# Kernel optimization log

Hardware: AMD Instinct MI355X
Metric: run time of the kernel (lower is better)

Reference implementation:

```python
"""Hybrid decoder layer with parallel head groups (Hymba-style), conditioned via adaLN.

Inputs:
  x : (BATCH, SEQ, D_MODEL) float32 residual stream
  c : (BATCH, D_MODEL) float32 per-sequence conditioning vector
  plus per-layer parameters stacked on a leading DEPTH axis.
Output:
  (BATCH, SEQ, D_MODEL) float32

Per layer:
  mixing sub-layer: RMSNorm -> adaLN shift/scale -> one combined input projection whose
  columns are split into an RG-LRU head group (Griffin recurrent block) and an RWKV-7
  time-mixing head group; both run causally over all positions; outputs are concatenated
  over head groups and sent through one output projection; adaLN-gated residual add.
  channel sub-layer: RMSNorm -> adaLN shift/scale -> SwiGLU -> adaLN-gated residual add.
Final RMSNorm.
"""
import jax, jax.numpy as jnp
from jax import lax
import numpy as np

D_MODEL = 2048
BATCH = 4
SEQ = 2048
DEPTH = 1

D_MIX = D_MODEL
D_LRU = D_MIX // 2
D_RWKV = D_MIX - D_LRU
LRU_HEADS = 4
LRU_HEAD_DIM = D_LRU // LRU_HEADS
CONV_WIDTH = 4
LRU_C = 8.0
RWKV_HEAD_DIM = 64
RWKV_HEADS = D_RWKV // RWKV_HEAD_DIM
W_LORA = 64
A_LORA = 64
G_LORA = 160
RWKV_PROJ_W = 3 * D_RWKV + W_LORA + A_LORA + G_LORA
IN_W = 2 * D_LRU + RWKV_PROJ_W
D_FF = -(-8 * D_MODEL // (3 * 256)) * 256
N_MOD = 6
RMS_EPS = 1e-6
GN_EPS = 64e-5
L2_EPS = 1e-12


_IN_SPLITS = [D_LRU, 2 * D_LRU]
_RWKV_SPLITS = [int(s) for s in np.cumsum([D_RWKV, D_RWKV, D_RWKV, W_LORA, A_LORA])]


def rms_norm(x, g):
    xf = x.astype(jnp.float32)
    y = xf * lax.rsqrt(jnp.mean(xf * xf, axis=-1, keepdims=True) + RMS_EPS)
    return (y * g.astype(jnp.float32)).astype(x.dtype)


def modulate(h, shift, scale):
    return h * (1.0 + scale[:, None, :]) + shift[:, None, :]


def shift_prev(p):
    return jnp.pad(p[:, :-1], ((0, 0), (1, 0), (0, 0)))


def causal_depthwise_conv(u, w, b):
    S = u.shape[1]
    up = jnp.pad(u, ((0, 0), (CONV_WIDTH - 1, 0), (0, 0)))
    y = b
    for k in range(CONV_WIDTH):
        y = y + up[:, k:k + S] * w[k]
    return y


def _linear_scan_combine(c1, c2):
    a1, b1 = c1
    a2, b2 = c2
    return a1 * a2, a2 * b1 + b2


def rg_lru(u, wa, ba, wx, bx, lam):
    B, S, _ = u.shape
    uf = u.astype(jnp.float32)
    uh = uf.reshape(B, S, LRU_HEADS, LRU_HEAD_DIM)
    r = jax.nn.sigmoid(jnp.einsum('bshi,hij->bshj', uh, wa.astype(jnp.float32)).reshape(B, S, D_LRU) + ba)
    i = jax.nn.sigmoid(jnp.einsum('bshi,hij->bshj', uh, wx.astype(jnp.float32)).reshape(B, S, D_LRU) + bx)
    log_a = -LRU_C * r * jax.nn.softplus(-lam.astype(jnp.float32))
    a = jnp.exp(log_a)
    mult = jnp.sqrt(1.0 - jnp.exp(2.0 * log_a))
    is_first = (jnp.arange(S) == 0)[None, :, None]
    mult = jnp.where(is_first, 1.0, mult)
    b = mult * (i * uf)
    _, h = lax.associative_scan(_linear_scan_combine, (a, b), axis=1)
    return h.astype(u.dtype)


def rwkv7_recurrence(r, log_decay, k, v, kk, a):
    B, S, H, N = r.shape
    decay = jnp.exp(log_decay)

    def step(state, inp):
        r_t, d_t, k_t, v_t, kk_t, a_t = inp
        sa = jnp.einsum('bhvk,bhk->bhv', state, -kk_t)
        state = (state * d_t[:, :, None, :]
                 + sa[..., None] * (kk_t * a_t)[:, :, None, :]
                 + v_t[..., None] * k_t[:, :, None, :])
        y_t = jnp.einsum('bhvk,bhk->bhv', state, r_t)
        return state, y_t

    xs = tuple(jnp.moveaxis(t, 1, 0) for t in (r, decay, k, v, kk, a))
    s0 = jnp.zeros((B, H, N, N), jnp.float32)
    _, y = lax.scan(step, s0, xs)
    return jnp.moveaxis(y, 0, 1)


def rwkv7_mix(p, mu, w0, w2, a0, a2, g2, k_k, k_a, r_k, ln_g, ln_b):
    B, S, _ = p.shape
    dt = p.dtype
    p = p + (shift_prev(p) - p) * mu
    r, k, v, wl, al, gl = jnp.split(p, _RWKV_SPLITS, axis=-1)
    w = -jax.nn.softplus(-(w0 + jnp.tanh(wl) @ w2)) - 0.5
    log_decay = -jnp.exp(w.astype(jnp.float32))
    a = jax.nn.sigmoid(a0 + al @ a2)
    g = jax.nn.sigmoid(gl) @ g2
    hs = (B, S, RWKV_HEADS, RWKV_HEAD_DIM)
    kk = (k * k_k).astype(jnp.float32).reshape(hs)
    kk = kk / jnp.maximum(jnp.linalg.norm(kk, axis=-1, keepdims=True), L2_EPS)
    k = k * (1.0 + (a - 1.0) * k_a)
    rf = r.astype(jnp.float32).reshape(hs)
    kf = k.astype(jnp.float32).reshape(hs)
    vf = v.astype(jnp.float32).reshape(hs)
    af = a.astype(jnp.float32).reshape(hs)
    y = rwkv7_recurrence(rf, log_decay.reshape(hs), kf, vf, kk, af)
    mean = jnp.mean(y, axis=-1, keepdims=True)
    var = jnp.mean(jnp.square(y - mean), axis=-1, keepdims=True)
    y = ((y - mean) * lax.rsqrt(var + GN_EPS)).reshape(B, S, D_RWKV)
    y = y * ln_g.astype(jnp.float32) + ln_b.astype(jnp.float32)
    bonus = jnp.sum(rf * kf * r_k.astype(jnp.float32), axis=-1, keepdims=True) * vf
    y = y + bonus.reshape(B, S, D_RWKV)
    return (y * g.astype(jnp.float32)).astype(dt)


def setup_inputs(seed: int = 0) -> dict:
    key = jax.random.key(seed)
    ks = iter(jax.random.split(key, 32))
    nrm = lambda shape, s: jax.random.normal(next(ks), shape, jnp.float32) * s
    L = DEPTH
    u = jax.random.uniform(next(ks), (L, D_LRU), jnp.float32, 0.9, 0.999)
    base = u ** (1.0 / LRU_C)
    lru_lambda = jnp.log(base) - jnp.log1p(-base)
    return {
        "x": nrm((BATCH, SEQ, D_MODEL), 1.0),
        "c": nrm((BATCH, D_MODEL), 1.0),
        "w_ada": nrm((L, D_MODEL, N_MOD * D_MODEL), 0.5 * D_MODEL ** -0.5),
        "b_ada": nrm((L, N_MOD * D_MODEL), 0.02),
        "norm_mix_g": 1.0 + nrm((L, D_MODEL), 0.02),
        "w_in": nrm((L, D_MODEL, IN_W), D_MODEL ** -0.5),
        "conv_w": nrm((L, CONV_WIDTH, D_LRU), CONV_WIDTH ** -0.5),
        "conv_b": nrm((L, D_LRU), 0.01),
        "lru_wa": nrm((L, LRU_HEADS, LRU_HEAD_DIM, LRU_HEAD_DIM), LRU_HEAD_DIM ** -0.5),
        "lru_ba": nrm((L, D_LRU), 0.01),
        "lru_wx": nrm((L, LRU_HEADS, LRU_HEAD_DIM, LRU_HEAD_DIM), LRU_HEAD_DIM ** -0.5),
        "lru_bx": nrm((L, D_LRU), 0.01),
        "lru_lambda": lru_lambda,
        "rwkv_mu": jax.random.uniform(next(ks), (L, RWKV_PROJ_W), jnp.float32),
        "rwkv_w0": jax.random.uniform(next(ks), (L, D_RWKV), jnp.float32, -6.5, -1.5),
        "rwkv_w2": nrm((L, W_LORA, D_RWKV), W_LORA ** -0.5),
        "rwkv_a0": nrm((L, D_RWKV), 0.5),
        "rwkv_a2": nrm((L, A_LORA, D_RWKV), A_LORA ** -0.5),
        "rwkv_g2": nrm((L, G_LORA, D_RWKV), G_LORA ** -0.5),
        "rwkv_k_k": 0.85 + nrm((L, D_RWKV), 0.05),
        "rwkv_k_a": 1.0 + nrm((L, D_RWKV), 0.05),
        "rwkv_r_k": nrm((L, RWKV_HEADS, RWKV_HEAD_DIM), 0.1),
        "rwkv_ln_g": 1.0 + nrm((L, D_RWKV), 0.02),
        "rwkv_ln_b": nrm((L, D_RWKV), 0.01),
        "w_out": nrm((L, D_MIX, D_MODEL), D_MIX ** -0.5),
        "norm_ffn_g": 1.0 + nrm((L, D_MODEL), 0.02),
        "w_gu": nrm((L, D_MODEL, 2 * D_FF), D_MODEL ** -0.5),
        "w_down": nrm((L, D_FF, D_MODEL), D_FF ** -0.5),
        "final_norm_g": 1.0 + nrm((D_MODEL,), 0.02),
    }


def reference(x, c, w_ada, b_ada, norm_mix_g, w_in, conv_w, conv_b, lru_wa, lru_ba,
              lru_wx, lru_bx, lru_lambda, rwkv_mu, rwkv_w0, rwkv_w2, rwkv_a0, rwkv_a2,
              rwkv_g2, rwkv_k_k, rwkv_k_a, rwkv_r_k, rwkv_ln_g, rwkv_ln_b, w_out,
              norm_ffn_g, w_gu, w_down, final_norm_g):
    c_act = jax.nn.silu(c)
    for l in range(DEPTH):
        mod = c_act @ w_ada[l] + b_ada[l]
        sh_m, sc_m, g_m, sh_f, sc_f, g_f = jnp.split(mod, N_MOD, axis=-1)

        h = modulate(rms_norm(x, norm_mix_g[l]), sh_m, sc_m)
        p = h @ w_in[l]
        p_lru, p_gate, p_rwkv = jnp.split(p, _IN_SPLITS, axis=-1)
        u = causal_depthwise_conv(p_lru, conv_w[l], conv_b[l])
        y_a = rg_lru(u, lru_wa[l], lru_ba[l], lru_wx[l], lru_bx[l], lru_lambda[l]) * jax.nn.gelu(p_gate)
        y_b = rwkv7_mix(p_rwkv, rwkv_mu[l], rwkv_w0[l], rwkv_w2[l], rwkv_a0[l], rwkv_a2[l],
                        rwkv_g2[l], rwkv_k_k[l], rwkv_k_a[l], rwkv_r_k[l], rwkv_ln_g[l], rwkv_ln_b[l])
        mix = jnp.concatenate([y_a, y_b], axis=-1) @ w_out[l]
        x = x + g_m[:, None, :] * mix

        h = modulate(rms_norm(x, norm_ffn_g[l]), sh_f, sc_f)
        gate, up = jnp.split(h @ w_gu[l], 2, axis=-1)
        x = x + g_f[:, None, :] * ((jax.nn.silu(gate) * up) @ w_down[l])
    return rms_norm(x, final_norm_g)
```

## Files before the change

kernel.hip:

```cpp
#include <hip/hip_runtime.h>
#include <cstdio>
#include <cstdint>

#ifndef MK_N_LAUNCHES
#define MK_N_LAUNCHES 1
#endif

namespace pg8 {
#define PG8_LAS __attribute__((address_space(3)))
typedef unsigned short bf16_t;
typedef short bf16x8 __attribute__((ext_vector_type(8)));
typedef float f32x4 __attribute__((ext_vector_type(4)));
typedef float f32x2 __attribute__((ext_vector_type(2)));
typedef unsigned u32x4 __attribute__((ext_vector_type(4)));
typedef unsigned u32x2 __attribute__((ext_vector_type(2)));
constexpr int BM = 256, BK = 64, HALF = 128, HTB = HALF * BK * 2, STAGE_BYTES = 8 * HTB, NXCD = 8, WGM = 8;

__host__ __device__ __forceinline__ int lds_byte(int r, int c) { const int st = (r >> 4) * 2 + (c >> 5), rr = r & 15, cc = c & 31, ob = rr * 64 + cc * 2; return st * 1024 + (ob ^ (((ob >> 9) & 1) << 5)); }
__host__ __device__ __forceinline__ void stage_rc(int b, int& R, int& C) { const int st = b / 1024, sb = b % 1024, swz = sb ^ (((sb >> 9) & 1) << 5); R = (st >> 1) * 16 + swz / 64; C = (st & 1) * 32 + (swz % 64) / 2; }
__host__ __device__ __forceinline__ int perm32(int rho) { const int n = rho >> 4, i = rho & 15; return 8 * (i >> 2) + 4 * n + (i & 3); }

struct Unit { int pm, pn, z; };
struct Gemm { const bf16_t* A; const bf16_t* Bt; int lda, ldb, K; long zA, zB; };

struct StaticOrder {
    int nM, nN, nwg, G, c;
    __host__ __device__ void init(int M, int N, int G_, int c_) { nM = M / BM; nN = N / BM; nwg = nM * nN; G = G_; c = c_; }
    __host__ __device__ bool next(int i, Unit& u) const {
        const long L = (long)i * G + c; if (L >= nwg) return false;
        int wgid = (int)L; { const int q = nwg / NXCD, r = nwg % NXCD, xcd = wgid % NXCD, off = wgid / NXCD; wgid = (xcd < r ? xcd * (q + 1) : r * (q + 1) + (xcd - r) * q) + off; }
        const int nig = WGM * nN, gid = wgid / nig, fm = gid * WGM, gsz = (nM - fm) < WGM ? (nM - fm) : WGM;
        u.pm = fm + ((wgid % nig) % gsz); u.pn = (wgid % nig) / gsz; u.z = 0; return true;
    }
};
struct LruOrder {
    int G, c;
    __host__ __device__ bool next(int i, Unit& u) const { const int L = i * G + c; if (L >= 256) return false; u.z = L >> 6; u.pm = (L & 63) >> 1; u.pn = L & 1; return true; }
};

__device__ __forceinline__ unsigned cvt_pk_bf16(float lo, float hi) { unsigned r; asm volatile("v_cvt_pk_bf16_f32 %0, %1, %2" : "=v"(r) : "v"(lo), "v"(hi)); return r; }
__device__ __forceinline__ float fast_sigmoid(float x) { return __builtin_amdgcn_rcpf(1.0f + __builtin_amdgcn_exp2f(-1.44269504089f * x)); }
__device__ __forceinline__ float gelu_tanh(float x) { const float t = x + 0.044715f * x * x * x; return x * __builtin_amdgcn_rcpf(1.0f + __builtin_amdgcn_exp2f(-2.30220819814f * t)); }
__device__ __forceinline__ float bf_lo(unsigned w) { return __uint_as_float(w << 16); }
__device__ __forceinline__ float bf_hi(unsigned w) { return __uint_as_float(w & 0xffff0000u); }

struct EpiP {
    static constexpr bool PERM = true;
    bf16_t* O; int ldc;
    __device__ __forceinline__ void operator()(f32x4 (&acc)[2][2][4][2], const Unit& u, int wr, int wc, int fr, int fq) const {
        const int row0 = u.pm * BM + wr * 64 + fr, col0 = u.pn * BM + wc * 32 + 8 * fq;
        const bool gel = (u.pn >= 4 && u.pn < 8);
#pragma unroll
        for (int ai = 0; ai < 2; ++ai)
#pragma unroll
            for (int m = 0; m < 4; ++m) { bf16_t* rowp = O + (size_t)(row0 + ai * HALF + m * 16) * ldc + col0;
#pragma unroll
                for (int bj = 0; bj < 2; ++bj) { f32x4 v0 = acc[ai][bj][m][0], v1 = acc[ai][bj][m][1];
                    if (gel) {
#pragma unroll
                        for (int i = 0; i < 4; ++i) { v0[i] = gelu_tanh(v0[i]); v1[i] = gelu_tanh(v1[i]); } }
                    u32x4 w; w.x = cvt_pk_bf16(v0[0], v0[1]); w.y = cvt_pk_bf16(v0[2], v0[3]); w.z = cvt_pk_bf16(v1[0], v1[1]); w.w = cvt_pk_bf16(v1[2], v1[3]);
                    *(u32x4*)(rowp + bj * HALF) = w; } }
    }
};
struct EpiRes {
    static constexpr bool PERM = false;
    const float* base; float* out; const float* gate; int ldc; int gstride;
    __device__ __forceinline__ void operator()(f32x4 (&acc)[2][2][4][2], const Unit& u, int wr, int wc, int fr, int fq) const {
        const int row0 = u.pm * BM + wr * 64 + fr, col0 = u.pn * BM + wc * 32 + 4 * fq;
        const float* g = gate + (size_t)(u.pm >> 3) * gstride;
        f32x4 gv[2][2];
#pragma unroll
        for (int bj = 0; bj < 2; ++bj)
#pragma unroll
            for (int n = 0; n < 2; ++n) gv[bj][n] = *(const f32x4*)(g + col0 + bj * HALF + n * 16);
#pragma unroll
        for (int ai = 0; ai < 2; ++ai)
#pragma unroll
            for (int m = 0; m < 4; ++m) { const size_t off = (size_t)(row0 + ai * HALF + m * 16) * ldc + col0;
#pragma unroll
                for (int bj = 0; bj < 2; ++bj)
#pragma unroll
                    for (int n = 0; n < 2; ++n) { const f32x4 b = *(const f32x4*)(base + off + bj * HALF + n * 16);
                        *(f32x4*)(out + off + bj * HALF + n * 16) = b + gv[bj][n] * acc[ai][bj][m][n]; } }
    }
};
struct EpiSwiglu {
    static constexpr bool PERM = true;
    bf16_t* O; int ldc;
    __device__ __forceinline__ void operator()(f32x4 (&acc)[2][2][4][2], const Unit& u, int wr, int wc, int fr, int fq) const {
        const int row0 = u.pm * BM + wr * 64 + fr, col0 = u.pn * HALF + wc * 32 + 8 * fq;
#pragma unroll
        for (int ai = 0; ai < 2; ++ai)
#pragma unroll
            for (int m = 0; m < 4; ++m) { bf16_t* rowp = O + (size_t)(row0 + ai * HALF + m * 16) * ldc + col0;
                f32x4 o0, o1;
#pragma unroll
                for (int i = 0; i < 4; ++i) { const float g0 = acc[ai][0][m][0][i], g1 = acc[ai][0][m][1][i];
                    o0[i] = g0 * fast_sigmoid(g0) * acc[ai][1][m][0][i]; o1[i] = g1 * fast_sigmoid(g1) * acc[ai][1][m][1][i]; }
                u32x4 w; w.x = cvt_pk_bf16(o0[0], o0[1]); w.y = cvt_pk_bf16(o0[2], o0[3]); w.z = cvt_pk_bf16(o1[0], o1[1]); w.w = cvt_pk_bf16(o1[2], o1[3]);
                *(u32x4*)rowp = w; }
    }
};
struct EpiLora {
    static constexpr bool PERM = false;
    float* DEC; float* AA; bf16_t* GG; const float* w0; const float* a0;
    __device__ __forceinline__ void operator()(f32x4 (&acc)[2][2][4][2], const Unit& u, int wr, int wc, int fr, int fq) const {
        const int row0 = u.pm * BM + wr * 64 + fr, blk = u.pn >> 2, col0 = (u.pn & 3) * BM + wc * 32 + 4 * fq;
        if (blk == 2) {
#pragma unroll
            for (int ai = 0; ai < 2; ++ai)
#pragma unroll
                for (int m = 0; m < 4; ++m) { const size_t off = (size_t)(row0 + ai * HALF + m * 16) * 1024 + col0;
#pragma unroll
                    for (int bj = 0; bj < 2; ++bj)
#pragma unroll
                        for (int n = 0; n < 2; ++n) { const f32x4 v = acc[ai][bj][m][n]; u32x2 w; w.x = cvt_pk_bf16(v[0], v[1]); w.y = cvt_pk_bf16(v[2], v[3]);
                            *(u32x2*)(GG + off + bj * HALF + n * 16) = w; } }
        } else {
            const float* bias = blk == 0 ? w0 : a0; float* dst = blk == 0 ? DEC : AA;
            f32x4 bv[2][2];
#pragma unroll
            for (int bj = 0; bj < 2; ++bj)
#pragma unroll
                for (int n = 0; n < 2; ++n) bv[bj][n] = *(const f32x4*)(bias + col0 + bj * HALF + n * 16);
#pragma unroll
            for (int ai = 0; ai < 2; ++ai)
#pragma unroll
                for (int m = 0; m < 4; ++m) { const size_t off = (size_t)(row0 + ai * HALF + m * 16) * 1024 + col0;
#pragma unroll
                    for (int bj = 0; bj < 2; ++bj)
#pragma unroll
                        for (int n = 0; n < 2; ++n) { f32x4 v = acc[ai][bj][m][n] + bv[bj][n];
#pragma unroll
                            for (int i = 0; i < 4; ++i) { const float s = fast_sigmoid(v[i]); v[i] = blk == 0 ? __builtin_amdgcn_exp2f(-0.875053840f * s) : s; }
                            *(f32x4*)(dst + off + bj * HALF + n * 16) = v; } }
        }
    }
};
__device__ __forceinline__ float dpp_shr(float x, float fill, int d) {
    const int xi = __float_as_int(x), fi = __float_as_int(fill); int r;
    switch (d) { case 1: r = __builtin_amdgcn_update_dpp(fi, xi, 0x111, 0xf, 0xf, false); break; case 2: r = __builtin_amdgcn_update_dpp(fi, xi, 0x112, 0xf, 0xf, false); break;
                 case 4: r = __builtin_amdgcn_update_dpp(fi, xi, 0x114, 0xf, 0xf, false); break; default: r = __builtin_amdgcn_update_dpp(fi, xi, 0x118, 0xf, 0xf, false); break; }
    return __int_as_float(r);
}
struct EpiLru {
    static constexpr bool PERM = false;
    const bf16_t* U; const float* ba; const float* bx; const float* lam; bf16_t* HLOC; bf16_t* PCUM; float* PSEG; float* HSEG;
    __device__ __forceinline__ void operator()(f32x4 (&acc)[2][2][4][2], const Unit& u, int wr, int wc, int fr, int fq) const {
        const int lane = fq * 16 + fr;
        const int c0 = u.z * 256 + u.pn * HALF + wc * 32 + 4 * fq;
        f32x4 ba4[2], bx4[2], c8[2];
#pragma unroll
        for (int n = 0; n < 2; ++n) { ba4[n] = *(const f32x4*)(ba + c0 + 16 * n); bx4[n] = *(const f32x4*)(bx + c0 + 16 * n); const f32x4 l = *(const f32x4*)(lam + c0 + 16 * n);
#pragma unroll
            for (int i = 0; i < 4; ++i) { const float z = -l[i]; c8[n][i] = 8.0f * (fmaxf(z, 0.f) + log1pf(__expf(-fabsf(z)))); } }
        const int bsrc = ((lane & 48) | 15) << 2;
#pragma unroll
        for (int ai = 0; ai < 2; ++ai) {
            const int t0 = u.pm * BM + ai * HALF + wr * 64;
            f32x4 cA[2], cB[2];
#pragma unroll
            for (int n = 0; n < 2; ++n) { cA[n] = (f32x4){1.f, 1.f, 1.f, 1.f}; cB[n] = (f32x4){0.f, 0.f, 0.f, 0.f}; }
#pragma unroll
            for (int m = 0; m < 4; ++m) { const int t = t0 + 16 * m + fr; const bool first = (t & 2047) == 0;
#pragma unroll
                for (int n = 0; n < 2; ++n) { const u32x2 uw = *(const u32x2*)(U + (size_t)t * 1024 + c0 + 16 * n);
                    const float uu[4] = {bf_lo(uw.x), bf_hi(uw.x), bf_lo(uw.y), bf_hi(uw.y)};
                    f32x4 A, B;
#pragma unroll
                    for (int i = 0; i < 4; ++i) { const float r = fast_sigmoid(acc[ai][0][m][n][i] + ba4[n][i]), ig = fast_sigmoid(acc[ai][1][m][n][i] + bx4[n][i]);
                        const float la = -c8[n][i] * r, a = __expf(la), x2 = 2.0f * la;
                        float om;
                        if (x2 > -0.25f) { float q = 1.0f / 5040.0f; q = q * x2 + 1.0f / 720.0f; q = q * x2 + 1.0f / 120.0f; q = q * x2 + 1.0f / 24.0f; q = q * x2 + 1.0f / 6.0f; q = q * x2 + 0.5f; q = q * x2 + 1.0f; om = -(q * x2); }
                        else om = 1.0f - a * a;
                        const float mult = first ? 1.0f : sqrtf(om);
                        float a_ = a, b_ = mult * ig * uu[i];
#pragma unroll
                        for (int d = 1; d < 16; d <<= 1) { const float ap = dpp_shr(a_, 1.0f, d), bp = dpp_shr(b_, 0.0f, d); b_ = a_ * bp + b_; a_ = a_ * ap; }
                        b_ = a_ * cB[n][i] + b_; a_ = a_ * cA[n][i];
                        A[i] = a_; B[i] = b_; }
#pragma unroll
                    for (int i = 0; i < 4; ++i) { cA[n][i] = __int_as_float(__builtin_amdgcn_ds_bpermute(bsrc, __float_as_int(A[i]))); cB[n][i] = __int_as_float(__builtin_amdgcn_ds_bpermute(bsrc, __float_as_int(B[i]))); }
                    u32x2 hw, pw; hw.x = cvt_pk_bf16(B[0], B[1]); hw.y = cvt_pk_bf16(B[2], B[3]); pw.x = cvt_pk_bf16(A[0], A[1]); pw.y = cvt_pk_bf16(A[2], A[3]);
                    *(u32x2*)(HLOC + (size_t)t * 1024 + c0 + 16 * n) = hw; *(u32x2*)(PCUM + (size_t)t * 1024 + c0 + 16 * n) = pw; } }
            if (fr == 0) { const int seg = t0 >> 6;
#pragma unroll
                for (int n = 0; n < 2; ++n) { *(f32x4*)(PSEG + (size_t)seg * 1024 + c0 + 16 * n) = cA[n]; *(f32x4*)(HSEG + (size_t)seg * 1024 + c0 + 16 * n) = cB[n]; } }
        }
    }
};

template <class Epi, class Sched, bool ALIGN_EPI = false>
__device__ __forceinline__ void gemm_phase(PG8_LAS unsigned char* lds, const Gemm g, const Sched& S, const Epi& E) {
    const int tid = threadIdx.x, wid = __builtin_amdgcn_readfirstlane(tid >> 6), lane = tid & 63, wr = wid >> 2, wc = wid & 3, fr = lane & 15, fq = lane >> 4;
    int K_ = g.K; asm volatile("" : "+s"(K_));
    const int K = K_, nt = K / BK;
    unsigned voffA[2], voffB[2];
#pragma unroll
    for (int i = 0; i < 2; ++i) { int R, C; stage_rc(tid * 16 + i * 8192, R, C); const int Rb = Epi::PERM ? ((R & ~31) + perm32(R & 31)) : R;
        voffA[i] = (unsigned)(R * g.lda + C) * 2u; voffB[i] = (unsigned)(Rb * g.ldb + C) * 2u; }
    const size_t kstep = (size_t)(BK * 2);
    const size_t hstepA = (size_t)HALF * g.lda * 2, hstepB = (size_t)HALF * g.ldb * 2;
    const size_t tstepA = 2 * hstepA, tstepB = 2 * hstepB;
    const unsigned ldsw = (unsigned)wid * 1024u;
    const int aoff = lds_byte(wr * 64 + fr, fq * 8), boff = lds_byte(wc * 32 + fr, fq * 8);
#define PG8_SA(b, h) (((b) * 2 + (h)) * HTB)
#define PG8_SB(b, h) ((4 + (b) * 2 + (h)) * HTB)
#define PG8_STAGE(bufoff, gbase, voff) do { _Pragma("unroll") for (int _i = 0; _i < 2; ++_i) \
        __builtin_amdgcn_global_load_lds((const unsigned*)((const char*)(gbase) + (voff)[_i]), (PG8_LAS unsigned*)(lds + (bufoff) + ldsw + _i * 8192), 16, 0, 0); } while (0)
#define PG8_LDA(dst, b, h) do { _Pragma("unroll") for (int m = 0; m < 4; ++m) _Pragma("unroll") for (int k = 0; k < 2; ++k) dst[m][k] = *(const PG8_LAS bf16x8*)(lds + PG8_SA(b, h) + aoff + m * 2048 + k * 1024); } while (0)
#define PG8_LDB(dst, b, h) do { _Pragma("unroll") for (int n = 0; n < 2; ++n) _Pragma("unroll") for (int k = 0; k < 2; ++k) dst[n][k] = *(const PG8_LAS bf16x8*)(lds + PG8_SB(b, h) + boff + n * 2048 + k * 1024); } while (0)
#define PG8_MMA(ai, bj, At, Bt) do { __builtin_amdgcn_s_setprio(1); _Pragma("unroll") for (int m = 0; m < 4; ++m) _Pragma("unroll") for (int n = 0; n < 2; ++n) _Pragma("unroll") for (int k = 0; k < 2; ++k) \
        acc[ai][bj][m][n] = __builtin_amdgcn_mfma_f32_16x16x32_bf16(Bt[n][k], At[m][k], acc[ai][bj][m][n], 0, 0, 0); __builtin_amdgcn_s_setprio(0); } while (0)
#define PG8_WAIT_V(n) asm volatile("s_waitcnt vmcnt(" #n ")" ::: "memory")
#define PG8_WAIT_L(n) asm volatile("s_waitcnt lgkmcnt(" #n ")" ::: "memory")
#define PG8_BAR __builtin_amdgcn_s_barrier()
#define PG8_SCHED __builtin_amdgcn_sched_barrier(0)
    Unit cur, nxt; int ui = 0;
    if (!S.next(0, cur)) return;
    f32x4 acc[2][2][4][2];
#pragma unroll
    for (int a = 0; a < 2; ++a)
#pragma unroll
        for (int b = 0; b < 2; ++b)
#pragma unroll
            for (int m = 0; m < 4; ++m)
#pragma unroll
                for (int n = 0; n < 2; ++n) acc[a][b][m][n] = (f32x4){0.f, 0.f, 0.f, 0.f};
    bf16x8 At[4][2], B0[2][2], B1[2][2];
    const char* cA = (const char*)(g.A + cur.z * g.zA) + (size_t)cur.pm * tstepA; const char* cB = (const char*)(g.Bt + cur.z * g.zB) + (size_t)cur.pn * tstepB;
    PG8_STAGE(PG8_SB(0, 0), cB, voffB); PG8_STAGE(PG8_SB(0, 1), cB + hstepB, voffB); PG8_STAGE(PG8_SA(0, 0), cA, voffA); PG8_STAGE(PG8_SA(0, 1), cA + hstepA, voffA);
    if (wr == 1) PG8_BAR;
    PG8_WAIT_V(2); PG8_BAR;
    PG8_STAGE(PG8_SB(1, 0), cB + kstep, voffB); PG8_STAGE(PG8_SA(1, 0), cA + kstep, voffA); PG8_STAGE(PG8_SB(1, 1), cB + hstepB + kstep, voffB);
    PG8_WAIT_V(6); PG8_BAR;
    for (;;) {
        const bool has_next = S.next(ui + 1, nxt);
        const char* nA = has_next ? (const char*)(g.A + nxt.z * g.zA) + (size_t)nxt.pm * tstepA : cA; const char* nB = has_next ? (const char*)(g.Bt + nxt.z * g.zB) + (size_t)nxt.pn * tstepB : cB;
        for (int t = 0; t < nt; t += 2) {
            const bool last = (t == nt - 2);
            const char* a1 = cA + (size_t)(t + 1) * kstep;
            const char* a2 = last ? nA : cA + (size_t)(t + 2) * kstep; const char* b2 = last ? nB : cB + (size_t)(t + 2) * kstep;
            const char* a3 = a2 + kstep; const char* b3 = b2 + kstep;
            PG8_LDB(B0, 0, 0); PG8_LDB(B1, 0, 1); PG8_SCHED; PG8_LDA(At, 0, 0); PG8_STAGE(PG8_SA(1, 1), a1 + hstepA, voffA);
            PG8_WAIT_V(8); PG8_WAIT_L(0); PG8_BAR; PG8_MMA(0, 0, At, B0); PG8_MMA(0, 1, At, B1); PG8_BAR; PG8_SCHED;
            PG8_LDA(At, 0, 1); PG8_STAGE(PG8_SB(0, 0), b2, voffB); PG8_STAGE(PG8_SB(0, 1), b2 + hstepB, voffB); PG8_STAGE(PG8_SA(0, 0), a2, voffA);
            PG8_WAIT_V(8); PG8_WAIT_L(0); PG8_BAR; PG8_MMA(1, 0, At, B0); PG8_MMA(1, 1, At, B1); PG8_BAR; PG8_SCHED;
            PG8_LDB(B0, 1, 0); PG8_LDB(B1, 1, 1); PG8_SCHED; PG8_LDA(At, 1, 0); PG8_STAGE(PG8_SA(0, 1), a2 + hstepA, voffA);
            PG8_WAIT_V(8); PG8_WAIT_L(0); PG8_BAR; PG8_MMA(0, 0, At, B0); PG8_MMA(0, 1, At, B1); PG8_BAR; PG8_SCHED;
            PG8_LDA(At, 1, 1); PG8_STAGE(PG8_SB(1, 0), b3, voffB); PG8_STAGE(PG8_SB(1, 1), b3 + hstepB, voffB); PG8_STAGE(PG8_SA(1, 0), a3, voffA);
            PG8_WAIT_V(8); PG8_WAIT_L(0); PG8_BAR; PG8_MMA(1, 0, At, B0); PG8_MMA(1, 1, At, B1); PG8_BAR; PG8_SCHED;
        }
        if constexpr (ALIGN_EPI) { if (wr == 0) PG8_BAR; }
        { int fr_ = fr, fq_ = fq; asm volatile("" : "+v"(fr_), "+v"(fq_));
          E(acc, cur, wr, wc, fr_, fq_); }
        if (!has_next) break;
#pragma unroll
        for (int a = 0; a < 2; ++a)
#pragma unroll
            for (int b = 0; b < 2; ++b)
#pragma unroll
                for (int m = 0; m < 4; ++m)
#pragma unroll
                    for (int n = 0; n < 2; ++n) acc[a][b][m][n] = (f32x4){0.f, 0.f, 0.f, 0.f};
        cur = nxt; cA = nA; cB = nB; ++ui;
        if constexpr (ALIGN_EPI) { if (wr == 1) PG8_BAR; }
    }
    PG8_WAIT_V(0);
    if constexpr (!ALIGN_EPI) { if (wr == 0) PG8_BAR; }
    PG8_BAR;
#undef PG8_SA
#undef PG8_SB
#undef PG8_STAGE
#undef PG8_LDA
#undef PG8_LDB
#undef PG8_MMA
#undef PG8_WAIT_V
#undef PG8_WAIT_L
#undef PG8_BAR
#undef PG8_SCHED
}
}

constexpr int NWAVES = 8;
constexpr int N_LAUNCHES = MK_N_LAUNCHES;
constexpr int PER_PHASE = 11;
constexpr int NB = 4, SEQ = 2048, DM = 2048, M = NB * SEQ;
constexpr int DL = 1024, DR = 1024, NH = 16, HD = 64;
constexpr int INW = 5408, INWP = 5632;
constexpr int PROJW = 3360;
constexpr int DFF = 5632, NMODC = 6 * DM;
constexpr int LK = 384;
constexpr int NSEG = M / 64;

constexpr size_t MiB = 1u << 20;
constexpr size_t WS_CTL = 0, CTL_ZERO_BYTES = 64 * 1024;
constexpr size_t WS_MODP = 1 * MiB;
constexpr size_t WS_MOD = 2 * MiB;
constexpr size_t WS_LRUW = 3 * MiB;
constexpr size_t WS_LORAW = 4 * MiB;
constexpr size_t WS_SEG = 7 * MiB;
constexpr size_t WS_WIN = 8 * MiB;
constexpr size_t WS_WOUT = 30 * MiB;
constexpr size_t WS_WGU = 38 * MiB;
constexpr size_t WS_WDN = 82 * MiB;
constexpr size_t WS_H = 104 * MiB;
constexpr size_t WS_U = 104 * MiB;
constexpr size_t WS_AL = 120 * MiB;
constexpr size_t WS_P = 136 * MiB;
constexpr size_t WS_DEC = 224 * MiB;
constexpr size_t WS_AA = 256 * MiB;
constexpr size_t WS_GG = 288 * MiB;
constexpr size_t WS_HLOC = 304 * MiB;
constexpr size_t WS_PCUM = 320 * MiB;
constexpr size_t WS_MIX = 336 * MiB;
constexpr size_t WS_END = 368 * MiB;
constexpr int CW_BAR = 1024;

constexpr int RING_OFF = 0, RING_BYTES = 131072;
constexpr int LDSCTL_OFF = RING_BYTES, MISC_OFF = LDSCTL_OFF + 320;
constexpr int LDS_BYTES = 147456;

#define GAS __attribute__((address_space(1)))
#define LAS __attribute__((address_space(3)))
typedef unsigned short bf16;
typedef unsigned v4u __attribute__((ext_vector_type(4)));
typedef unsigned v2u __attribute__((ext_vector_type(2)));
typedef float f32x4 __attribute__((ext_vector_type(4)));
typedef float f32x2 __attribute__((ext_vector_type(2)));
typedef GAS unsigned gu32;
#define RLX_AGENT __ATOMIC_RELAXED, __HIP_MEMORY_SCOPE_AGENT
#define LDS_WAIT() asm volatile("s_waitcnt lgkmcnt(0)" ::: "memory")
__device__ __forceinline__ unsigned f2bf(float f) { unsigned u = __builtin_bit_cast(unsigned, f); return (u + 0x7fffu + ((u >> 16) & 1u)) >> 16; }
__device__ __forceinline__ unsigned pk2(float lo, float hi) { return f2bf(lo) | (f2bf(hi) << 16); }
__device__ __forceinline__ float bflo(unsigned w) { return __uint_as_float(w << 16); }
__device__ __forceinline__ float bfhi(unsigned w) { return __uint_as_float(w & 0xffff0000u); }

#define XB_TMO      128
#define XB_XCNT(j)  (256  + 64 * (j))
#define XB_XSUB(j)  (1280 + 64 * (j))
#define XB_XGEN(j)  (2304 + 64 * (j))
#define XB_TOP      3328
#define XB_TOPGEN   3392
#define XCD_BAR_WORDS 3456
#define XB_SPIN_CAP (1u << 20)
__device__ __forceinline__ unsigned xb_ld(unsigned* p)              { return __hip_atomic_load(p, __ATOMIC_RELAXED, __HIP_MEMORY_SCOPE_AGENT); }
__device__ __forceinline__ unsigned xb_add(unsigned* p, unsigned v) { return __hip_atomic_fetch_add(p, v, __ATOMIC_RELAXED, __HIP_MEMORY_SCOPE_AGENT); }
__device__ __forceinline__ unsigned xb_xcc_id() { return (unsigned)__builtin_amdgcn_s_getreg((3 << 11) | 20) & 0xFu; }
#define XB_SPIN(cond, bar) do { unsigned _sp = 0; while (cond) { __builtin_amdgcn_s_sleep(1); \
    if ((++_sp & 255u) == 0u) { if (xb_ld(&(bar)[XB_TMO])) break; if (_sp > XB_SPIN_CAP) { atomicAdd(&(bar)[XB_TMO], 1u); break; } } } } while (0)
struct XcdBarrier { unsigned* bar; unsigned x; volatile LAS unsigned* st; };
__device__ __forceinline__ XcdBarrier xcd_barrier_post(unsigned* bar, volatile LAS unsigned* st) {
    XcdBarrier b; b.bar = bar; b.x = xb_xcc_id(); b.st = st;
    if (threadIdx.x == 0) (void)xb_add(&bar[XB_XCNT(b.x)], 1u);
    return b;
}
__device__ __forceinline__ void xcd_barrier_complete(unsigned* bar, unsigned x, unsigned& nloc, unsigned& nx) {
    const unsigned G = gridDim.x * gridDim.y * gridDim.z;
    unsigned sum, cnt, mine, sp = 0u;
    for (;;) {
        sum = 0u; cnt = 0u; mine = 0u;
#pragma unroll
        for (unsigned j = 0; j < 16; ++j) { const unsigned c = xb_ld(&bar[XB_XCNT(j)]); sum += c; cnt += (c > 0u) ? 1u : 0u; mine = (j == x) ? c : mine; }
        if (sum == G) break;
        __builtin_amdgcn_s_sleep(1);
        if ((++sp & 255u) == 0u) { if (xb_ld(&bar[XB_TMO])) break; if (sp > XB_SPIN_CAP) { atomicAdd(&bar[XB_TMO], 1u); break; } }
    }
    nloc = mine > 0u ? mine : 1u; nx = cnt > 0u ? cnt : 1u;
}
__device__ __forceinline__ void xcd_barrier(const XcdBarrier& b) {
    asm volatile("s_waitcnt vmcnt(0)" ::: "memory");
    __syncthreads();
    if (threadIdx.x == 0) {
        unsigned* bar = b.bar;
        __builtin_amdgcn_s_waitcnt(0);
        unsigned nloc = b.st[0], nx = b.st[1];
        if (nloc == 0u) { xcd_barrier_complete(bar, b.x, nloc, nx); b.st[0] = nloc; b.st[1] = nx; }
        const unsigned old = xb_add(&bar[XB_XSUB(b.x)], 1u);
        const unsigned gen = old / nloc;
        if (old + 1u == (gen + 1u) * nloc) {
            __builtin_amdgcn_fence(__ATOMIC_RELEASE, "agent");
            asm volatile("s_waitcnt vmcnt(0)" ::: "memory");
            const unsigned og = xb_add(&bar[XB_TOP], 1u);
            const unsigned tg = og / nx;
            if (og + 1u == (tg + 1u) * nx) xb_add(&bar[XB_TOPGEN], 1u);
            else XB_SPIN(xb_ld(&bar[XB_TOPGEN]) == tg, bar);
            __builtin_amdgcn_fence(__ATOMIC_ACQUIRE, "agent");
            xb_add(&bar[XB_XGEN(b.x)], 1u);
            asm volatile("s_waitcnt vmcnt(0)" ::: "memory");
        } else {
            XB_SPIN(xb_ld(&bar[XB_XGEN(b.x)]) == gen, bar);
            __builtin_amdgcn_fence(__ATOMIC_ACQUIRE, "agent");
            asm volatile("s_waitcnt vmcnt(0)" ::: "memory");
        }
    }
    __syncthreads();
}

struct Frame {
    LAS unsigned char* lds;
    int tid, lane, wave;
    int vcu, G;
};
struct Args { const float* in[29]; float* out; unsigned char* ws; int ph_lo, ph_hi; };

__device__ __forceinline__ float wave_sum(float v) {
#pragma unroll
    for (int o = 1; o < 64; o <<= 1) v += __shfl_xor(v, o);
    return v;
}
__device__ __forceinline__ void transpose_item(const float* W, int N, bf16* WT, int ldk, int k0, int n0, int drow0, LAS float* scr, int lane) {
#pragma unroll 8
    for (int i = 0; i < 32; ++i) { const int kk = 2 * i + (lane >> 5); scr[kk * 33 + (lane & 31)] = W[(size_t)(k0 + kk) * N + n0 + (lane & 31)]; }
    LDS_WAIT(); asm volatile("" ::: "memory");
    const int c = lane & 7;
#pragma unroll
    for (int j = 0; j < 4; ++j) { const int n = (lane >> 3) + 8 * j; const LAS float* s = scr + (8 * c) * 33 + n;
        v4u o; o.x = pk2(s[0 * 33], s[1 * 33]); o.y = pk2(s[2 * 33], s[3 * 33]); o.z = pk2(s[4 * 33], s[5 * 33]); o.w = pk2(s[6 * 33], s[7 * 33]);
        *(GAS v4u*)(WT + (size_t)(drow0 + n) * ldk + k0 + 8 * c) = o; }
    LDS_WAIT(); asm volatile("" ::: "memory");
}

constexpr int I_WIN = (DM / 64) * (INW / 32);
constexpr int I_WOUT = (DM / 64) * (DM / 32);
constexpr int I_LRU = 8 * 4 * 8;
constexpr int I_ZERO = INWP - INW;
constexpr int P0_ITEMS = I_WIN + I_WOUT + I_LRU + I_ZERO;
__device__ __forceinline__ void p0_item(const Args& a, int it, LAS float* scr, int lane) {
    unsigned char* ws = a.ws;
    if (it < I_WIN) { const int nblk = INW / 32, kb = it / nblk, nb = it % nblk; transpose_item(a.in[5], INW, (bf16*)(ws + WS_WIN), DM, 64 * kb, 32 * nb, 32 * nb, scr, lane); return; } it -= I_WIN;
    if (it < I_WOUT) { const int nblk = DM / 32, kb = it / nblk, nb = it % nblk; transpose_item(a.in[24], DM, (bf16*)(ws + WS_WOUT), DM, 64 * kb, 32 * nb, 32 * nb, scr, lane); return; } it -= I_WOUT;
    if (it < I_LRU) { const int hm = it >> 5, h = hm >> 1, mat = hm & 1, kb = (it >> 3) & 3, nb = it & 7, n0 = 32 * nb;
        const float* W = (mat ? a.in[10] : a.in[8]) + (size_t)h * 256 * 256;
        transpose_item(W, 256, (bf16*)(ws + WS_LRUW), 256, 64 * kb, n0, h * 512 + 256 * (n0 >> 7) + 128 * mat + (n0 & 127), scr, lane); return; } it -= I_LRU;
    { GAS v4u* o = (GAS v4u*)((bf16*)(ws + WS_WIN) + (size_t)(INW + it) * DM) + lane;
#pragma unroll
      for (int j = 0; j < 4; ++j) o[64 * j] = (v4u){0u, 0u, 0u, 0u}; }
}
__device__ __forceinline__ void p0_prologue(const Args& a, Frame& F) {
    const int wg = blockIdx.x;
    LAS float* scr = (LAS float*)(F.lds + RING_OFF + F.wave * 16384);
    if (wg < 192) {
        const int slab = wg % 48, ks = wg / 48, k0 = ks * 512 + F.wave * 64;
        const float* cin = a.in[1];
        float ca[4];
#pragma unroll
        for (int b = 0; b < 4; ++b) { const float c = cin[b * DM + k0 + F.lane]; ca[b] = c / (1.0f + __expf(-c)); }
        f32x4 acc[4];
#pragma unroll
        for (int b = 0; b < 4; ++b) acc[b] = (f32x4){0.f, 0.f, 0.f, 0.f};
        const GAS f32x4* wp = (const GAS f32x4*)(a.in[2] + (size_t)k0 * NMODC + slab * 256) + F.lane;
#pragma unroll 16
        for (int i = 0; i < 64; ++i) { const f32x4 w = wp[(size_t)i * (NMODC / 4)];
#pragma unroll
            for (int b = 0; b < 4; ++b) { const float s = __shfl(ca[b], i); acc[b] += w * s; } }
        LAS f32x4* red = (LAS f32x4*)(F.lds + RING_OFF);
#pragma unroll
        for (int b = 0; b < 4; ++b) red[(F.wave * 4 + b) * 64 + F.lane] = acc[b];
        __syncthreads();
        if (F.tid < 256) { const int b = F.tid >> 6, l = F.tid & 63; f32x4 s = red[(0 * 4 + b) * 64 + l];
#pragma unroll
            for (int w = 1; w < 8; ++w) s += red[(w * 4 + b) * 64 + l];
            *(GAS f32x4*)((float*)(a.ws + WS_MODP) + ((size_t)(ks * 4 + b) * NMODC + slab * 256 + l * 4)) = s; }
        __syncthreads();
    }
    if (wg >= 192) { for (int it = (wg - 192) * 8 + F.wave; it < 4096; it += 512) p0_item(a, it, scr, F.lane); }
    else { for (int it = 4096 + wg * 8 + F.wave; it < P0_ITEMS; it += 1536) p0_item(a, it, scr, F.lane); }
    { const int gt = wg * 512 + F.tid;
      for (int idx = gt; idx < 3 * 48 * 1024; idx += 256 * 512) { const int nn = idx & 1023, kc = (idx >> 10) % 48, blk = idx / (48 * 1024);
        const float* W = blk == 0 ? a.in[15] : (blk == 1 ? a.in[17] : a.in[18]);
        const int klo = blk == 0 ? 0 : (blk == 1 ? 64 : 128), khi = blk == 0 ? 64 : (blk == 1 ? 128 : 288);
        float v[8];
#pragma unroll
        for (int j = 0; j < 8; ++j) { const int k = 8 * kc + j; v[j] = (k >= klo && k < khi) ? W[(size_t)(k - klo) * 1024 + nn] : 0.f; }
        v4u o; o.x = pk2(v[0], v[1]); o.y = pk2(v[2], v[3]); o.z = pk2(v[4], v[5]); o.w = pk2(v[6], v[7]);
        *(GAS v4u*)((bf16*)(a.ws + WS_LORAW) + (size_t)(blk * 1024 + nn) * LK + 8 * kc) = o; } }
}

template <int MODE>
__device__ __forceinline__ void norm_phase(const Args& a, Frame& F) {
    LAS float* G1 = (LAS float*)(F.lds + RING_OFF);
    LAS float* S1 = G1 + DM;
    const int row0 = F.vcu * 32, b = row0 / SEQ;
    const float* gain = MODE == 0 ? a.in[4] : (MODE == 1 ? a.in[25] : a.in[28]);
    const float* modp = (const float*)(a.ws + WS_MODP); const float* mod = (const float*)(a.ws + WS_MOD); const float* bada = a.in[3];
    for (int k = F.tid; k < DM; k += 512) {
        float sh = 0.f, sc = 0.f;
        if (MODE == 0) { sh = bada[k]; sc = bada[DM + k];
#pragma unroll
            for (int ks = 0; ks < 4; ++ks) { sh += modp[(size_t)(ks * 4 + b) * NMODC + k]; sc += modp[(size_t)(ks * 4 + b) * NMODC + DM + k]; } }
        else if (MODE == 1) { sh = mod[(size_t)b * NMODC + 3 * DM + k]; sc = mod[(size_t)b * NMODC + 4 * DM + k]; }
        G1[k] = gain[k] * (1.0f + sc); S1[k] = sh;
    }
    if (MODE == 0 && F.tid < 192) { const int idx = blockIdx.x * 192 + F.tid, bb = idx / NMODC, j = idx % NMODC; float s = bada[j];
#pragma unroll
        for (int ks = 0; ks < 4; ++ks) s += modp[(size_t)(ks * 4 + bb) * NMODC + j];
        ((float*)(a.ws + WS_MOD))[idx] = s; }
    __syncthreads();
    const float* src = MODE == 0 ? a.in[0] : a.out;
    for (int rr = F.wave; rr < 32; rr += NWAVES) {
        const int row = row0 + rr;
        const GAS f32x4* xr = (const GAS f32x4*)(src + (size_t)row * DM) + F.lane;
        f32x4 v[8]; float s = 0.f;
#pragma unroll
        for (int j = 0; j < 8; ++j) { v[j] = xr[64 * j]; s += (v[j].x * v[j].x + v[j].y * v[j].y) + (v[j].z * v[j].z + v[j].w * v[j].w); }
        const float rstd = 1.0f / sqrtf(wave_sum(s) * (1.0f / DM) + 1e-6f);
        if (MODE == 2) { GAS f32x4* o = (GAS f32x4*)(a.out + (size_t)row * DM) + F.lane;
#pragma unroll
            for (int j = 0; j < 8; ++j) { const f32x4 g = *(LAS f32x4*)(G1 + 256 * j + 4 * F.lane); o[64 * j] = v[j] * rstd * g; } }
        else { GAS v2u* o = (GAS v2u*)((bf16*)(a.ws + WS_H) + (size_t)row * DM) + F.lane;
#pragma unroll
            for (int j = 0; j < 8; ++j) { const f32x4 g = *(LAS f32x4*)(G1 + 256 * j + 4 * F.lane), sh = *(LAS f32x4*)(S1 + 256 * j + 4 * F.lane);
                const f32x4 y = v[j] * rstd * g + sh; v2u w; w.x = pk2(y.x, y.y); w.y = pk2(y.z, y.w); o[64 * j] = w; } }
    }
    __syncthreads();
}

__device__ __forceinline__ void prep_phase(const Args& a, Frame& F) {
    const bf16* P = (const bf16*)(a.ws + WS_P); bf16* U = (bf16*)(a.ws + WS_U); bf16* AL = (bf16*)(a.ws + WS_AL);
    const int row0 = F.vcu * 32, tb0 = row0 & (SEQ - 1), c = 2 * F.tid;
    const float* cw = a.in[6]; const float* cb = a.in[7]; const float* mu = a.in[13];
    float w[4][2], bb[2];
#pragma unroll
    for (int k = 0; k < 4; ++k) { w[k][0] = cw[k * DL + c]; w[k][1] = cw[k * DL + c + 1]; }
    bb[0] = cb[c]; bb[1] = cb[c + 1];
    const bool lor = F.tid < LK / 2; const int j = 2 * F.tid;
    float m0 = 0.f, m1 = 0.f; if (lor && j < 288) { m0 = mu[3072 + j]; m1 = mu[3072 + j + 1]; }
    unsigned p3 = 0u, p2 = 0u, p1 = 0u, lp = 0u;
    if (tb0 != 0) { p3 = *(const GAS unsigned*)(P + (size_t)(row0 - 3) * INWP + c); p2 = *(const GAS unsigned*)(P + (size_t)(row0 - 2) * INWP + c); p1 = *(const GAS unsigned*)(P + (size_t)(row0 - 1) * INWP + c);
        if (lor && j < 288) lp = *(const GAS unsigned*)(P + (size_t)(row0 - 1) * INWP + 5120 + j); }
    for (int rr = 0; rr < 32; ++rr) { const int t = row0 + rr;
        const unsigned p0 = *(const GAS unsigned*)(P + (size_t)t * INWP + c);
        const float u0 = bb[0] + w[0][0] * bflo(p3) + w[1][0] * bflo(p2) + w[2][0] * bflo(p1) + w[3][0] * bflo(p0);
        const float u1 = bb[1] + w[0][1] * bfhi(p3) + w[1][1] * bfhi(p2) + w[2][1] * bfhi(p1) + w[3][1] * bfhi(p0);
        *(GAS unsigned*)(U + (size_t)t * DL + c) = pk2(u0, u1);
        p3 = p2; p2 = p1; p1 = p0;
        if (lor) { float o0 = 0.f, o1 = 0.f;
            if (j < 288) { const unsigned q = *(const GAS unsigned*)(P + (size_t)t * INWP + 5120 + j);
                const float x0 = bflo(q) + (bflo(lp) - bflo(q)) * m0, x1 = bfhi(q) + (bfhi(lp) - bfhi(q)) * m1; lp = q;
                if (j < 64) { o0 = 1.0f - 2.0f * __builtin_amdgcn_rcpf(1.0f + __builtin_amdgcn_exp2f(2.88539008178f * x0)); o1 = 1.0f - 2.0f * __builtin_amdgcn_rcpf(1.0f + __builtin_amdgcn_exp2f(2.88539008178f * x1)); }
                else if (j < 128) { o0 = x0; o1 = x1; }
                else { o0 = pg8::fast_sigmoid(x0); o1 = pg8::fast_sigmoid(x1); } }
            *(GAS unsigned*)(AL + (size_t)t * LK + j) = pk2(o0, o1); }
    }
}

constexpr int TC = 32;
constexpr int CH_F = TC * 6 * 64;
__device__ __forceinline__ float dpp_x1(float x) { return __int_as_float(__builtin_amdgcn_update_dpp(0, __float_as_int(x), 0xB1, 0xf, 0xf, true)); }
__device__ __forceinline__ float dpp_x2(float x) { return __int_as_float(__builtin_amdgcn_update_dpp(0, __float_as_int(x), 0x4E, 0xf, 0xf, true)); }
__device__ __forceinline__ float dpp_hm(float x) { return __int_as_float(__builtin_amdgcn_update_dpp(0, __float_as_int(x), 0x141, 0xf, 0xf, true)); }
__device__ __forceinline__ float dpp_rm(float x) { return __int_as_float(__builtin_amdgcn_update_dpp(0, __float_as_int(x), 0x140, 0xf, 0xf, true)); }
__device__ __forceinline__ float red8(float x) { x += dpp_x1(x); x += dpp_x2(x); x += dpp_hm(x); return x; }
__device__ __forceinline__ float red16(float x) { x = red8(x); x += dpp_rm(x); return x; }

struct RwkvLoad { v2u pr, pk, pv, qr, qk, qv; f32x4 aa, dd; };
__device__ __forceinline__ void rwkv_issue(const Args& a, int bh, int chunk, int tid, RwkvLoad& L) {
    const int b = bh >> 4, hd = bh & 15, tt = tid >> 4, jq = tid & 15, tl = chunk * TC + tt, t = b * SEQ + tl, cc = hd * 64 + 4 * jq;
    const bf16* P = (const bf16*)(a.ws + WS_P) + (size_t)t * INWP + 2048 + cc;
    L.pr = *(const GAS v2u*)(P); L.pk = *(const GAS v2u*)(P + 1024); L.pv = *(const GAS v2u*)(P + 2048);
    if (tl > 0) { L.qr = *(const GAS v2u*)(P - INWP); L.qk = *(const GAS v2u*)(P - INWP + 1024); L.qv = *(const GAS v2u*)(P - INWP + 2048); }
    else { L.qr = (v2u){0u, 0u}; L.qk = (v2u){0u, 0u}; L.qv = (v2u){0u, 0u}; }
    L.aa = *(const GAS f32x4*)((const float*)(a.ws + WS_AA) + (size_t)t * DR + cc);
    L.dd = *(const GAS f32x4*)((const float*)(a.ws + WS_DEC) + (size_t)t * DR + cc);
}
__device__ __forceinline__ f32x4 unpack4(v2u w) { return (f32x4){bflo(w.x), bfhi(w.x), bflo(w.y), bfhi(w.y)}; }

__device__ __forceinline__ void rwkv_phase(const Args& a, Frame& F) {
    const int bh = blockIdx.x, b = bh >> 4, hd = bh & 15, tid = F.tid;
    LAS float* buf = (LAS float*)(F.lds + RING_OFF);
    LAS float* YB = buf + 2 * CH_F;
    LAS float* RK = YB + TC * 64;
    const int tt = tid >> 4, jq = tid & 15, cc = hd * 64 + 4 * jq;
    const f32x4 mur = *(const GAS f32x4*)(a.in[13] + cc), muk = *(const GAS f32x4*)(a.in[13] + 1024 + cc), muv = *(const GAS f32x4*)(a.in[13] + 2048 + cc);
    const f32x4 kkw = *(const GAS f32x4*)(a.in[19] + cc), kaw = *(const GAS f32x4*)(a.in[20] + cc), rkw = *(const GAS f32x4*)(a.in[21] + cc);
    const f32x4 lng = *(const GAS f32x4*)(a.in[22] + cc), lnb = *(const GAS f32x4*)(a.in[23] + cc);
    const int v = tid >> 3, kq = tid & 7;
    float st[8];
#pragma unroll
    for (int j = 0; j < 8; ++j) st[j] = 0.f;
    RwkvLoad L;
    rwkv_issue(a, bh, 0, tid, L);
    constexpr int NCH = SEQ / TC;
    for (int ch = 0; ch <= NCH; ++ch) {
        if (ch < NCH) {
            LAS float* B = buf + (ch & 1) * CH_F + tt * 384 + 4 * jq;
            const f32x4 pr = unpack4(L.pr), pk = unpack4(L.pk), pv = unpack4(L.pv), qr = unpack4(L.qr), qk = unpack4(L.qk), qv = unpack4(L.qv);
            const f32x4 xr = pr + (qr - pr) * mur, xk = pk + (qk - pk) * muk, xv = pv + (qv - pv) * muv;
            const f32x4 kr = xk * kkw;
            const float ss = red16((kr.x * kr.x + kr.y * kr.y) + (kr.z * kr.z + kr.w * kr.w));
            const float inv = 1.0f / fmaxf(sqrtf(ss), 1e-12f);
            const f32x4 kk = kr * inv;
            const f32x4 km = xk * (1.0f + (L.aa - 1.0f) * kaw);
            const f32x4 rkp = xr * km * rkw;
            const float rk = red16((rkp.x + rkp.y) + (rkp.z + rkp.w));
            *(LAS f32x4*)(B) = xr; *(LAS f32x4*)(B + 64) = L.dd; *(LAS f32x4*)(B + 128) = km; *(LAS f32x4*)(B + 192) = -kk; *(LAS f32x4*)(B + 256) = kk * L.aa; *(LAS f32x4*)(B + 320) = xv;
            if (jq == 0) RK[(ch & 1) * TC + tt] = rk;
        }
        __syncthreads();
        if (ch > 0) { const int pc = ch - 1, t = b * SEQ + pc * TC + tt;
            const f32x4 y = *(LAS f32x4*)(YB + tt * 64 + 4 * jq);
            const float mean = red16((y.x + y.y) + (y.z + y.w)) * (1.0f / 64.0f);
            const f32x4 dy = y - mean;
            const float var = red16((dy.x * dy.x + dy.y * dy.y) + (dy.z * dy.z + dy.w * dy.w)) * (1.0f / 64.0f);
            const float rs = 1.0f / sqrtf(var + 64e-5f);
            const f32x4 vv = *(LAS f32x4*)(buf + (pc & 1) * CH_F + tt * 384 + 320 + 4 * jq);
            const float rk = RK[(pc & 1) * TC + tt];
            const f32x4 g = unpack4(*(const GAS v2u*)((const bf16*)(a.ws + WS_GG) + (size_t)t * DR + cc));
            const f32x4 o = (dy * rs * lng + lnb + vv * rk) * g;
            v2u w; w.x = pk2(o.x, o.y); w.y = pk2(o.z, o.w);
            *(GAS v2u*)((bf16*)(a.ws + WS_MIX) + (size_t)t * DM + DL + cc) = w; }
        if (ch == NCH) break;
        if (ch + 1 < NCH) rwkv_issue(a, bh, ch + 1, tid, L);
        __syncthreads();
        const LAS float* B = buf + (ch & 1) * CH_F + 8 * kq;
#pragma unroll 4
        for (int s = 0; s < TC; ++s) { const LAS float* q = B + s * 384;
            const f32x4 r0 = *(const LAS f32x4*)(q), r1 = *(const LAS f32x4*)(q + 4), d0 = *(const LAS f32x4*)(q + 64), d1 = *(const LAS f32x4*)(q + 68);
            const f32x4 k0 = *(const LAS f32x4*)(q + 128), k1 = *(const LAS f32x4*)(q + 132), a0 = *(const LAS f32x4*)(q + 192), a1 = *(const LAS f32x4*)(q + 196);
            const f32x4 b0 = *(const LAS f32x4*)(q + 256), b1 = *(const LAS f32x4*)(q + 260);
            const float vv = q[320 - 8 * kq + v];
            float sa = (st[0] * a0.x + st[1] * a0.y) + (st[2] * a0.z + st[3] * a0.w) + (st[4] * a1.x + st[5] * a1.y) + (st[6] * a1.z + st[7] * a1.w);
            sa = red8(sa);
            st[0] = st[0] * d0.x + (sa * b0.x + vv * k0.x); st[1] = st[1] * d0.y + (sa * b0.y + vv * k0.y); st[2] = st[2] * d0.z + (sa * b0.z + vv * k0.z); st[3] = st[3] * d0.w + (sa * b0.w + vv * k0.w);
            st[4] = st[4] * d1.x + (sa * b1.x + vv * k1.x); st[5] = st[5] * d1.y + (sa * b1.y + vv * k1.y); st[6] = st[6] * d1.z + (sa * b1.z + vv * k1.z); st[7] = st[7] * d1.w + (sa * b1.w + vv * k1.w);
            float y = (st[0] * r0.x + st[1] * r0.y) + (st[2] * r0.z + st[3] * r0.w) + (st[4] * r1.x + st[5] * r1.y) + (st[6] * r1.z + st[7] * r1.w);
            y = red8(y);
            if (kq == 0) YB[s * 64 + v] = y;
        }
    }
    __syncthreads();
}

constexpr int I_WGU = (DM / 64) * (2 * DFF / 32);
constexpr int I_WDN = (DFF / 64) * (DM / 32);
__device__ __forceinline__ void p5_other(const Args& a, Frame& F) {
    const int ow = blockIdx.x - 64;
    unsigned char* ws = a.ws;
    if (ow < NSEG) { const int s = ow, sb = s & ~31, cq = F.tid & 255, rp = F.tid >> 8;
        const float* PS = (const float*)(ws + WS_SEG); const float* HS = PS + (size_t)NSEG * DL;
        f32x4 carry = (f32x4){0.f, 0.f, 0.f, 0.f};
        for (int s2 = sb; s2 < s; ++s2) { const f32x4 p = *(const GAS f32x4*)(PS + (size_t)s2 * DL + 4 * cq), h = *(const GAS f32x4*)(HS + (size_t)s2 * DL + 4 * cq); carry = p * carry + h; }
        for (int r = rp; r < 64; r += 2) { const size_t t = (size_t)s * 64 + r;
            const f32x4 hl = unpack4(*(const GAS v2u*)((const bf16*)(ws + WS_HLOC) + t * DL + 4 * cq)), pc = unpack4(*(const GAS v2u*)((const bf16*)(ws + WS_PCUM) + t * DL + 4 * cq));
            const f32x4 gt = unpack4(*(const GAS v2u*)((const bf16*)(ws + WS_P) + t * INWP + DL + 4 * cq));
            const f32x4 o = (hl + pc * carry) * gt; v2u w; w.x = pk2(o.x, o.y); w.y = pk2(o.z, o.w);
            *(GAS v2u*)((bf16*)(ws + WS_MIX) + t * DM + 4 * cq) = w; } }
    LAS float* scr = (LAS float*)(F.lds + RING_OFF + F.wave * 16384);
    for (int it = ow * 8 + F.wave; it < I_WGU + I_WDN; it += 192 * 8) {
        if (it < I_WGU) { const int nblk = 2 * DFF / 32, kb = it / nblk, nb = it % nblk, n0 = 32 * nb, mat = n0 >= DFF ? 1 : 0, f0 = n0 - mat * DFF;
            transpose_item(a.in[26], 2 * DFF, (bf16*)(ws + WS_WGU), DM, 64 * kb, n0, 256 * (f0 >> 7) + 128 * mat + (f0 & 127), scr, F.lane); }
        else { const int i2 = it - I_WGU, nblk = DM / 32, kb = i2 / nblk, nb = i2 % nblk; transpose_item(a.in[27], DM, (bf16*)(ws + WS_WDN), DFF, 64 * kb, 32 * nb, 32 * nb, scr, F.lane); }
    }
}

__global__ void __launch_bounds__(NWAVES * 64, 2) hybrid_fwd(Args args) {
    extern __shared__ __attribute__((aligned(16))) unsigned char lds[];
    Frame F;
    F.lds = (LAS unsigned char*)lds;
    F.tid = threadIdx.x; F.lane = F.tid & 63; F.wave = __builtin_amdgcn_readfirstlane(F.tid >> 6);
    F.G = gridDim.x; { const int bx = blockIdx.x; F.vcu = (bx % 8) * (F.G / 8) + bx / 8; }
    unsigned char* ws = args.ws;
    gu32* ctl = (gu32*)(ws + WS_CTL);
    for (int u = F.tid; u < (LDS_BYTES - LDSCTL_OFF) / 4; u += NWAVES * 64) ((LAS unsigned*)(F.lds + LDSCTL_OFF))[u] = 0u;
    __syncthreads();
    XcdBarrier bar; bar.bar = (unsigned*)(ctl + CW_BAR); bar.x = 0; bar.st = nullptr;
    if (N_LAUNCHES == 1) bar = xcd_barrier_post((unsigned*)(ctl + CW_BAR), (volatile LAS unsigned*)(F.lds + MISC_OFF) + 8);
    const int lo = args.ph_lo, hi = args.ph_hi;
#define IN(k) (lo <= (k) && (k) < hi)
#define SEAM(k) do { if (IN(k) && IN((k) + 1)) xcd_barrier(bar); } while (0)
    typedef pg8::bf16_t b16;

    if (IN(0)) { p0_prologue(args, F); } SEAM(0);
    if (IN(1)) { norm_phase<0>(args, F); } SEAM(1);
    if (IN(2)) {
        pg8::Gemm g{(const b16*)(ws + WS_H), (const b16*)(ws + WS_WIN), DM, DM, DM, 0, 0}; pg8::StaticOrder S; S.init(M, INWP, F.G, (int)blockIdx.x);
        pg8::EpiP E{(b16*)(ws + WS_P), INWP};
        pg8::gemm_phase<pg8::EpiP, pg8::StaticOrder, true>(F.lds + RING_OFF, g, S, E);
    } SEAM(2);
    if (IN(3)) { prep_phase(args, F); } SEAM(3);
    if (IN(4)) {
        { pg8::Gemm g{(const b16*)(ws + WS_U), (const b16*)(ws + WS_LRUW), DL, 256, 256, 256, 512 * 256}; pg8::LruOrder S{F.G, (int)blockIdx.x};
          pg8::EpiLru E{(const b16*)(ws + WS_U), args.in[9], args.in[11], args.in[12], (b16*)(ws + WS_HLOC), (b16*)(ws + WS_PCUM), (float*)(ws + WS_SEG), (float*)(ws + WS_SEG) + (size_t)NSEG * DL};
          pg8::gemm_phase<pg8::EpiLru, pg8::LruOrder, false>(F.lds + RING_OFF, g, S, E); }
        { pg8::Gemm g{(const b16*)(ws + WS_AL), (const b16*)(ws + WS_LORAW), LK, LK, LK, 0, 0}; pg8::StaticOrder S; S.init(M, 3072, F.G, (int)blockIdx.x);
          pg8::EpiLora E{(float*)(ws + WS_DEC), (float*)(ws + WS_AA), (b16*)(ws + WS_GG), args.in[14], args.in[16]};
          pg8::gemm_phase<pg8::EpiLora, pg8::StaticOrder, true>(F.lds + RING_OFF, g, S, E); }
    } SEAM(4);
    if (IN(5)) { if (blockIdx.x < 64) rwkv_phase(args, F); else p5_other(args, F); } SEAM(5);
    if (IN(6)) {
        pg8::Gemm g{(const b16*)(ws + WS_MIX), (const b16*)(ws + WS_WOUT), DM, DM, DM, 0, 0}; pg8::StaticOrder S; S.init(M, DM, F.G, (int)blockIdx.x);
        pg8::EpiRes E{args.in[0], args.out, (const float*)(ws + WS_MOD) + 2 * DM, DM, NMODC};
        pg8::gemm_phase<pg8::EpiRes, pg8::StaticOrder, false>(F.lds + RING_OFF, g, S, E);
    } SEAM(6);
    if (IN(7)) { norm_phase<1>(args, F); } SEAM(7);
    if (IN(8)) {
        pg8::Gemm g{(const b16*)(ws + WS_H), (const b16*)(ws + WS_WGU), DM, DM, DM, 0, 0}; pg8::StaticOrder S; S.init(M, 2 * DFF, F.G, (int)blockIdx.x);
        pg8::EpiSwiglu E{(b16*)(ws + WS_P), DFF};
        pg8::gemm_phase<pg8::EpiSwiglu, pg8::StaticOrder, true>(F.lds + RING_OFF, g, S, E);
    } SEAM(8);
    if (IN(9)) {
        pg8::Gemm g{(const b16*)(ws + WS_P), (const b16*)(ws + WS_WDN), DFF, DFF, DFF, 0, 0}; pg8::StaticOrder S; S.init(M, DM, F.G, (int)blockIdx.x);
        pg8::EpiRes E{args.out, args.out, (const float*)(ws + WS_MOD) + 5 * DM, DM, NMODC};
        pg8::gemm_phase<pg8::EpiRes, pg8::StaticOrder, false>(F.lds + RING_OFF, g, S, E);
    } SEAM(9);
    if (IN(10)) { norm_phase<2>(args, F); }
#undef IN
#undef SEAM
}

extern "C" void kernel_launch(void* const* d_in, const int* in_sizes, int n_in, void* d_out, int out_size, void* d_ws, size_t ws_size, hipStream_t stream) {
    static int grid = 0;
    if (grid == 0) {
        if (n_in != 29 || in_sizes[0] != M * DM || out_size != M * DM || ws_size < WS_END) {
            fprintf(stderr, "kernel_launch: unexpected shapes: n_in %d in0 %d out %d ws %zu (need %zu)\n", n_in, n_in > 0 ? in_sizes[0] : -1, out_size, ws_size, (size_t)WS_END); grid = -1; return; }
        int dev = 0, cus = 0, per_cu = 0;
        if (hipGetDevice(&dev) != hipSuccess || hipDeviceGetAttribute(&cus, hipDeviceAttributeMultiprocessorCount, dev) != hipSuccess) { grid = -1; return; }
        if (hipFuncSetAttribute((const void*)hybrid_fwd, hipFuncAttributeMaxDynamicSharedMemorySize, LDS_BYTES) != hipSuccess) { fprintf(stderr, "kernel_launch: hipFuncSetAttribute failed\n"); grid = -1; return; }
        if (hipOccupancyMaxActiveBlocksPerMultiprocessor(&per_cu, (const void*)hybrid_fwd, NWAVES * 64, LDS_BYTES) != hipSuccess || per_cu < 1) {
            fprintf(stderr, "kernel_launch: occupancy query reports %d workgroups per CU\n", per_cu); (void)hipGetLastError(); grid = -1; return; }
        grid = cus;
        if (grid != 256) { fprintf(stderr, "kernel_launch: built for a 256-CU device, found %d CUs\n", cus); grid = -1; return; }
    }
    if (grid < 0) return;
    (void)hipMemsetAsync((char*)d_ws + WS_CTL, 0, CTL_ZERO_BYTES, stream);
    Args a{};
    for (int i = 0; i < 29; ++i) a.in[i] = (const float*)d_in[i];
    a.out = (float*)d_out; a.ws = (unsigned char*)d_ws;
    if (N_LAUNCHES == 1) {
        a.ph_lo = 0; a.ph_hi = PER_PHASE;
        void* kargs[] = {&a};
        hipError_t e = hipLaunchCooperativeKernel((const void*)hybrid_fwd, dim3(grid), dim3(NWAVES * 64), kargs, LDS_BYTES, stream);
        if (e != hipSuccess) fprintf(stderr, "kernel_launch: cooperative launch failed: %s\n", hipGetErrorString(e));
    } else {
        for (int li = 0; li < PER_PHASE; ++li) { a.ph_lo = li; a.ph_hi = li + 1;
            hipLaunchKernelGGL(hybrid_fwd, dim3(grid), dim3(NWAVES * 64), LDS_BYTES, stream, a); }
    }
}
```

Measured before the change: 1.594 ms.

## Replace sequential RWKV-7 state scan with chunked MFMA formulation over 64-step chunks

```diff
diff --git a/kernel.hip b/kernel.hip
--- a/kernel.hip
+++ b/kernel.hip
@@ -4,6 +4,12 @@
 
 #ifndef MK_N_LAUNCHES
 #define MK_N_LAUNCHES 1
+#endif
+#ifndef PROBE_PHASE
+#define PROBE_PHASE -1
+#endif
+#ifndef PROBE_REPS
+#define PROBE_REPS 2
 #endif
 
 namespace pg8 {
@@ -38,7 +44,8 @@
     __host__ __device__ bool next(int i, Unit& u) const { const int L = i * G + c; if (L >= 256) return false; u.z = L >> 6; u.pm = (L & 63) >> 1; u.pn = L & 1; return true; }
 };
 
-__device__ __forceinline__ unsigned cvt_pk_bf16(float lo, float hi) { unsigned r; asm volatile("v_cvt_pk_bf16_f32 %0, %1, %2" : "=v"(r) : "v"(lo), "v"(hi)); return r; }
+typedef __bf16 bf16x2_t __attribute__((ext_vector_type(2)));
+__device__ __forceinline__ unsigned cvt_pk_bf16(float lo, float hi) { const f32x2 v = {lo, hi}; return __builtin_bit_cast(unsigned, __builtin_convertvector(v, bf16x2_t)); }
 __device__ __forceinline__ float fast_sigmoid(float x) { return __builtin_amdgcn_rcpf(1.0f + __builtin_amdgcn_exp2f(-1.44269504089f * x)); }
 __device__ __forceinline__ float gelu_tanh(float x) { const float t = x + 0.044715f * x * x * x; return x * __builtin_amdgcn_rcpf(1.0f + __builtin_amdgcn_exp2f(-2.30220819814f * t)); }
 __device__ __forceinline__ float bf_lo(unsigned w) { return __uint_as_float(w << 16); }
@@ -102,48 +109,63 @@
                 *(u32x4*)rowp = w; }
     }
 };
-struct EpiLora {
-    static constexpr bool PERM = false;
-    float* DEC; float* AA; bf16_t* GG; const float* w0; const float* a0;
-    __device__ __forceinline__ void operator()(f32x4 (&acc)[2][2][4][2], const Unit& u, int wr, int wc, int fr, int fq) const {
-        const int row0 = u.pm * BM + wr * 64 + fr, blk = u.pn >> 2, col0 = (u.pn & 3) * BM + wc * 32 + 4 * fq;
-        if (blk == 2) {
-#pragma unroll
-            for (int ai = 0; ai < 2; ++ai)
-#pragma unroll
-                for (int m = 0; m < 4; ++m) { const size_t off = (size_t)(row0 + ai * HALF + m * 16) * 1024 + col0;
-#pragma unroll
-                    for (int bj = 0; bj < 2; ++bj)
-#pragma unroll
-                        for (int n = 0; n < 2; ++n) { const f32x4 v = acc[ai][bj][m][n]; u32x2 w; w.x = cvt_pk_bf16(v[0], v[1]); w.y = cvt_pk_bf16(v[2], v[3]);
-                            *(u32x2*)(GG + off + bj * HALF + n * 16) = w; } }
-        } else {
-            const float* bias = blk == 0 ? w0 : a0; float* dst = blk == 0 ? DEC : AA;
-            f32x4 bv[2][2];
-#pragma unroll
-            for (int bj = 0; bj < 2; ++bj)
-#pragma unroll
-                for (int n = 0; n < 2; ++n) bv[bj][n] = *(const f32x4*)(bias + col0 + bj * HALF + n * 16);
-#pragma unroll
-            for (int ai = 0; ai < 2; ++ai)
-#pragma unroll
-                for (int m = 0; m < 4; ++m) { const size_t off = (size_t)(row0 + ai * HALF + m * 16) * 1024 + col0;
-#pragma unroll
-                    for (int bj = 0; bj < 2; ++bj)
-#pragma unroll
-                        for (int n = 0; n < 2; ++n) { f32x4 v = acc[ai][bj][m][n] + bv[bj][n];
-#pragma unroll
-                            for (int i = 0; i < 4; ++i) { const float s = fast_sigmoid(v[i]); v[i] = blk == 0 ? __builtin_amdgcn_exp2f(-0.875053840f * s) : s; }
-                            *(f32x4*)(dst + off + bj * HALF + n * 16) = v; } }
-        }
-    }
-};
 __device__ __forceinline__ float dpp_shr(float x, float fill, int d) {
     const int xi = __float_as_int(x), fi = __float_as_int(fill); int r;
     switch (d) { case 1: r = __builtin_amdgcn_update_dpp(fi, xi, 0x111, 0xf, 0xf, false); break; case 2: r = __builtin_amdgcn_update_dpp(fi, xi, 0x112, 0xf, 0xf, false); break;
                  case 4: r = __builtin_amdgcn_update_dpp(fi, xi, 0x114, 0xf, 0xf, false); break; default: r = __builtin_amdgcn_update_dpp(fi, xi, 0x118, 0xf, 0xf, false); break; }
     return __int_as_float(r);
 }
+struct EpiLora {
+    static constexpr bool PERM = false;
+    float* GD; float* AA; bf16_t* GG; const float* w0; const float* a0;
+    __device__ __forceinline__ void operator()(f32x4 (&acc)[2][2][4][2], const Unit& u, int wr, int wc, int fr, int fq) const {
+        const int row0 = u.pm * BM + wr * 64 + fr, blk = u.pn >> 2, col0 = (u.pn & 3) * BM + wc * 32 + 4 * fq;
+        if (blk == 2) {
+#pragma unroll
+            for (int ai = 0; ai < 2; ++ai)
+#pragma unroll
+                for (int m = 0; m < 4; ++m) { const size_t off = (size_t)(row0 + ai * HALF + m * 16) * 1024 + col0;
+#pragma unroll
+                    for (int bj = 0; bj < 2; ++bj)
+#pragma unroll
+                        for (int n = 0; n < 2; ++n) { const f32x4 v = acc[ai][bj][m][n]; u32x2 w; w.x = cvt_pk_bf16(v[0], v[1]); w.y = cvt_pk_bf16(v[2], v[3]);
+                            *(u32x2*)(GG + off + bj * HALF + n * 16) = w; } }
+        } else if (blk == 1) {
+            f32x4 bv[2][2];
+#pragma unroll
+            for (int bj = 0; bj < 2; ++bj)
+#pragma unroll
+                for (int n = 0; n < 2; ++n) bv[bj][n] = *(const f32x4*)(a0 + col0 + bj * HALF + n * 16);
+#pragma unroll
+            for (int ai = 0; ai < 2; ++ai)
+#pragma unroll
+                for (int m = 0; m < 4; ++m) { const size_t off = (size_t)(row0 + ai * HALF + m * 16) * 1024 + col0;
+#pragma unroll
+                    for (int bj = 0; bj < 2; ++bj)
+#pragma unroll
+                        for (int n = 0; n < 2; ++n) { f32x4 v = acc[ai][bj][m][n] + bv[bj][n];
+#pragma unroll
+                            for (int i = 0; i < 4; ++i) v[i] = fast_sigmoid(v[i]);
+                            *(f32x4*)(AA + off + bj * HALF + n * 16) = v; } }
+        } else {
+            const int lane = fq * 16 + fr, bsrc = ((lane & 48) | 15) << 2;
+#pragma unroll
+            for (int bj = 0; bj < 2; ++bj)
+#pragma unroll
+                for (int n = 0; n < 2; ++n) { const f32x4 bv = *(const f32x4*)(w0 + col0 + bj * HALF + n * 16);
+#pragma unroll
+                    for (int ai = 0; ai < 2; ++ai) { f32x4 carry = (f32x4){0.f, 0.f, 0.f, 0.f};
+#pragma unroll
+                        for (int m = 0; m < 4; ++m) { f32x4 v = acc[ai][bj][m][n] + bv;
+#pragma unroll
+                            for (int i = 0; i < 4; ++i) { float x = -0.60653065971f * fast_sigmoid(v[i]);
+#pragma unroll
+                                for (int d = 1; d < 16; d <<= 1) x += dpp_shr(x, 0.0f, d);
+                                x += carry[i]; v[i] = x; carry[i] = __int_as_float(__builtin_amdgcn_ds_bpermute(bsrc, __float_as_int(x))); }
+                            *(f32x4*)(GD + (size_t)(row0 + ai * HALF + m * 16) * 1024 + col0 + bj * HALF + n * 16) = v; } } }
+        }
+    }
+};
 struct EpiLru {
     static constexpr bool PERM = false;
     const bf16_t* U; const float* ba; const float* bx; const float* lam; bf16_t* HLOC; bf16_t* PCUM; float* PSEG; float* HSEG;
@@ -309,7 +331,7 @@
 constexpr size_t WS_U = 104 * MiB;
 constexpr size_t WS_AL = 120 * MiB;
 constexpr size_t WS_P = 136 * MiB;
-constexpr size_t WS_DEC = 224 * MiB;
+constexpr size_t WS_GD = 224 * MiB;
 constexpr size_t WS_AA = 256 * MiB;
 constexpr size_t WS_GG = 288 * MiB;
 constexpr size_t WS_HLOC = 304 * MiB;
@@ -333,7 +355,7 @@
 #define RLX_AGENT __ATOMIC_RELAXED, __HIP_MEMORY_SCOPE_AGENT
 #define LDS_WAIT() asm volatile("s_waitcnt lgkmcnt(0)" ::: "memory")
 __device__ __forceinline__ unsigned f2bf(float f) { unsigned u = __builtin_bit_cast(unsigned, f); return (u + 0x7fffu + ((u >> 16) & 1u)) >> 16; }
-__device__ __forceinline__ unsigned pk2(float lo, float hi) { return f2bf(lo) | (f2bf(hi) << 16); }
+__device__ __forceinline__ unsigned pk2(float lo, float hi) { return pg8::cvt_pk_bf16(lo, hi); }
 __device__ __forceinline__ float bflo(unsigned w) { return __uint_as_float(w << 16); }
 __device__ __forceinline__ float bfhi(unsigned w) { return __uint_as_float(w & 0xffff0000u); }
 
@@ -546,91 +568,173 @@
     }
 }
 
-constexpr int TC = 32;
-constexpr int CH_F = TC * 6 * 64;
+constexpr int CT = 64;
+constexpr int MS = 72;
+constexpr int MATB = 64 * MS * 2;
+typedef short bf16x8 __attribute__((ext_vector_type(8)));
 __device__ __forceinline__ float dpp_x1(float x) { return __int_as_float(__builtin_amdgcn_update_dpp(0, __float_as_int(x), 0xB1, 0xf, 0xf, true)); }
 __device__ __forceinline__ float dpp_x2(float x) { return __int_as_float(__builtin_amdgcn_update_dpp(0, __float_as_int(x), 0x4E, 0xf, 0xf, true)); }
 __device__ __forceinline__ float dpp_hm(float x) { return __int_as_float(__builtin_amdgcn_update_dpp(0, __float_as_int(x), 0x141, 0xf, 0xf, true)); }
 __device__ __forceinline__ float dpp_rm(float x) { return __int_as_float(__builtin_amdgcn_update_dpp(0, __float_as_int(x), 0x140, 0xf, 0xf, true)); }
-__device__ __forceinline__ float red8(float x) { x += dpp_x1(x); x += dpp_x2(x); x += dpp_hm(x); return x; }
-__device__ __forceinline__ float red16(float x) { x = red8(x); x += dpp_rm(x); return x; }
-
-struct RwkvLoad { v2u pr, pk, pv, qr, qk, qv; f32x4 aa, dd; };
-__device__ __forceinline__ void rwkv_issue(const Args& a, int bh, int chunk, int tid, RwkvLoad& L) {
-    const int b = bh >> 4, hd = bh & 15, tt = tid >> 4, jq = tid & 15, tl = chunk * TC + tt, t = b * SEQ + tl, cc = hd * 64 + 4 * jq;
+__device__ __forceinline__ float red16(float x) { x += dpp_x1(x); x += dpp_x2(x); x += dpp_hm(x); x += dpp_rm(x); return x; }
+__device__ __forceinline__ f32x4 unpack4(v2u w) { return (f32x4){bflo(w.x), bfhi(w.x), bflo(w.y), bfhi(w.y)}; }
+__device__ __forceinline__ bf16x8 ldfrag(const LAS bf16* mat, int r0, int kk, int lr, int lq) { return *(const LAS bf16x8*)(mat + (r0 + lr) * MS + kk + 8 * lq); }
+__device__ __forceinline__ f32x4 mm64(f32x4 acc, const LAS bf16* A, int ar0, const LAS bf16* B, int br0, int lr, int lq) {
+    acc = __builtin_amdgcn_mfma_f32_16x16x32_bf16(ldfrag(A, ar0, 0, lr, lq), ldfrag(B, br0, 0, lr, lq), acc, 0, 0, 0);
+    acc = __builtin_amdgcn_mfma_f32_16x16x32_bf16(ldfrag(A, ar0, 32, lr, lq), ldfrag(B, br0, 32, lr, lq), acc, 0, 0, 0);
+    return acc;
+}
+__device__ __forceinline__ void st_tile(LAS bf16* Out, int i0, int j0, f32x4 v, int lr, int lq) {
+    v2u w; w.x = pg8::cvt_pk_bf16(v.x, v.y); w.y = pg8::cvt_pk_bf16(v.z, v.w); *(LAS v2u*)(Out + (i0 + lr) * MS + j0 + 4 * lq) = w; }
+
+struct RwkvLoad { v2u pr, pk, pv, qr, qk, qv; f32x4 aa, g, gp; };
+__device__ __forceinline__ void rwkv_issue(const Args& a, int bh, int tl, int jq, RwkvLoad& L) {
+    const int b = bh >> 4, hd = bh & 15, t = b * SEQ + tl, cc = hd * 64 + 4 * jq;
     const bf16* P = (const bf16*)(a.ws + WS_P) + (size_t)t * INWP + 2048 + cc;
     L.pr = *(const GAS v2u*)(P); L.pk = *(const GAS v2u*)(P + 1024); L.pv = *(const GAS v2u*)(P + 2048);
     if (tl > 0) { L.qr = *(const GAS v2u*)(P - INWP); L.qk = *(const GAS v2u*)(P - INWP + 1024); L.qv = *(const GAS v2u*)(P - INWP + 2048); }
     else { L.qr = (v2u){0u, 0u}; L.qk = (v2u){0u, 0u}; L.qv = (v2u){0u, 0u}; }
     L.aa = *(const GAS f32x4*)((const float*)(a.ws + WS_AA) + (size_t)t * DR + cc);
-    L.dd = *(const GAS f32x4*)((const float*)(a.ws + WS_DEC) + (size_t)t * DR + cc);
-}
-__device__ __forceinline__ f32x4 unpack4(v2u w) { return (f32x4){bflo(w.x), bfhi(w.x), bflo(w.y), bfhi(w.y)}; }
+    const float* G = (const float*)(a.ws + WS_GD) + (size_t)t * DR + cc;
+    L.g = *(const GAS f32x4*)(G);
+    if ((tl & (CT - 1)) != 0) L.gp = *(const GAS f32x4*)(G - DR); else L.gp = (f32x4){0.f, 0.f, 0.f, 0.f};
+}
+__device__ __forceinline__ f32x4 exp4(f32x4 x) { return (f32x4){__expf(x.x), __expf(x.y), __expf(x.z), __expf(x.w)}; }
+__device__ __forceinline__ void st4(LAS bf16* p, f32x4 v) { v2u w; w.x = pg8::cvt_pk_bf16(v.x, v.y); w.y = pg8::cvt_pk_bf16(v.z, v.w); *(LAS v2u*)p = w; }
+__device__ __forceinline__ void st4t(LAS bf16* p, f32x4 v) {
+    const unsigned a = pg8::cvt_pk_bf16(v.x, v.y), b = pg8::cvt_pk_bf16(v.z, v.w);
+    p[0] = (bf16)(a & 0xffffu); p[MS] = (bf16)(a >> 16); p[2 * MS] = (bf16)(b & 0xffffu); p[3 * MS] = (bf16)(b >> 16); }
 
 __device__ __forceinline__ void rwkv_phase(const Args& a, Frame& F) {
-    const int bh = blockIdx.x, b = bh >> 4, hd = bh & 15, tid = F.tid;
-    LAS float* buf = (LAS float*)(F.lds + RING_OFF);
-    LAS float* YB = buf + 2 * CH_F;
-    LAS float* RK = YB + TC * 64;
+    const int bh = blockIdx.x, b = bh >> 4, hd = bh & 15, tid = F.tid, w = F.wave, lr = F.lane & 15, lq = F.lane >> 4;
+    LAS unsigned char* base = F.lds + RING_OFF;
+#define MAT(i) ((LAS bf16*)(base + (i) * MATB))
+    LAS bf16* const AH = MAT(0); LAS bf16* const RH = MAT(1); LAS bf16* const BT = MAT(2); LAS bf16* const KT = MAT(3); LAS bf16* const KHT = MAT(4); LAS bf16* const BHT = MAT(5); LAS bf16* const VT = MAT(6);
+    LAS bf16* const LK = MAT(7); LAS bf16* const MK = MAT(8); LAS bf16* const MB = MAT(9); LAS bf16* const PA = MAT(10); LAS bf16* const PTA = MAT(11); LAS bf16* const TA = MAT(12); LAS bf16* const HT = MAT(13);
+    LAS bf16* const PB = BT; LAS bf16* const PTB = KT; LAS bf16* const TB = LK; LAS bf16* const ZT = MK; LAS bf16* const UT = PA;
+    LAS float* const YB = (LAS float*)(base + 2 * MATB);
+    LAS float* const GC = (LAS float*)(base + 14 * MATB);
+    LAS float* const RK = GC + 64;
+#undef MAT
     const int tt = tid >> 4, jq = tid & 15, cc = hd * 64 + 4 * jq;
     const f32x4 mur = *(const GAS f32x4*)(a.in[13] + cc), muk = *(const GAS f32x4*)(a.in[13] + 1024 + cc), muv = *(const GAS f32x4*)(a.in[13] + 2048 + cc);
     const f32x4 kkw = *(const GAS f32x4*)(a.in[19] + cc), kaw = *(const GAS f32x4*)(a.in[20] + cc), rkw = *(const GAS f32x4*)(a.in[21] + cc);
-    const f32x4 lng = *(const GAS f32x4*)(a.in[22] + cc), lnb = *(const GAS f32x4*)(a.in[23] + cc);
-    const int v = tid >> 3, kq = tid & 7;
-    float st[8];
-#pragma unroll
-    for (int j = 0; j < 8; ++j) st[j] = 0.f;
-    RwkvLoad L;
-    rwkv_issue(a, bh, 0, tid, L);
-    constexpr int NCH = SEQ / TC;
-    for (int ch = 0; ch <= NCH; ++ch) {
-        if (ch < NCH) {
-            LAS float* B = buf + (ch & 1) * CH_F + tt * 384 + 4 * jq;
+    for (int i = tid; i < MATB / 4; i += 512) ((LAS unsigned*)HT)[i] = 0u;
+    f32x4 hacc[2];
+    hacc[0] = (f32x4){0.f, 0.f, 0.f, 0.f}; hacc[1] = hacc[0];
+    RwkvLoad L0, L1;
+    rwkv_issue(a, bh, tt, jq, L0); rwkv_issue(a, bh, tt + 32, jq, L1);
+    f32x4 gcl = *(const GAS f32x4*)((const float*)(a.ws + WS_GD) + (size_t)(b * SEQ + CT - 1) * DR + cc);
+    constexpr int NCH = SEQ / CT;
+    for (int ch = 0; ch < NCH; ++ch) {
+#pragma unroll
+        for (int h2 = 0; h2 < 2; ++h2) { const RwkvLoad& L = h2 ? L1 : L0; const int t = tt + 32 * h2;
             const f32x4 pr = unpack4(L.pr), pk = unpack4(L.pk), pv = unpack4(L.pv), qr = unpack4(L.qr), qk = unpack4(L.qk), qv = unpack4(L.qv);
             const f32x4 xr = pr + (qr - pr) * mur, xk = pk + (qk - pk) * muk, xv = pv + (qv - pv) * muv;
             const f32x4 kr = xk * kkw;
             const float ss = red16((kr.x * kr.x + kr.y * kr.y) + (kr.z * kr.z + kr.w * kr.w));
             const float inv = 1.0f / fmaxf(sqrtf(ss), 1e-12f);
-            const f32x4 kk = kr * inv;
+            const f32x4 kk = kr * inv, be = kk * L.aa;
             const f32x4 km = xk * (1.0f + (L.aa - 1.0f) * kaw);
             const f32x4 rkp = xr * km * rkw;
             const float rk = red16((rkp.x + rkp.y) + (rkp.z + rkp.w));
-            *(LAS f32x4*)(B) = xr; *(LAS f32x4*)(B + 64) = L.dd; *(LAS f32x4*)(B + 128) = km; *(LAS f32x4*)(B + 192) = -kk; *(LAS f32x4*)(B + 256) = kk * L.aa; *(LAS f32x4*)(B + 320) = xv;
-            if (jq == 0) RK[(ch & 1) * TC + tt] = rk;
-        }
-        __syncthreads();
-        if (ch > 0) { const int pc = ch - 1, t = b * SEQ + pc * TC + tt;
-            const f32x4 y = *(LAS f32x4*)(YB + tt * 64 + 4 * jq);
+            const f32x4 eg = exp4(L.g), egp = exp4(L.gp), eng = exp4(-L.g), ec = exp4(gcl - L.g);
+            st4(AH + t * MS + 4 * jq, -kk * egp); st4(RH + t * MS + 4 * jq, xr * eg); st4(BT + t * MS + 4 * jq, be * eng); st4(KT + t * MS + 4 * jq, km * eng);
+            st4t(KHT + (4 * jq) * MS + t, km * ec); st4t(BHT + (4 * jq) * MS + t, be * ec); st4t(VT + (4 * jq) * MS + t, xv);
+            if (jq == 0) RK[t] = rk;
+            if (t == 0) *(LAS f32x4*)(GC + 4 * jq) = exp4(gcl);
+        }
+        if (ch + 1 < NCH) { const int tl = (ch + 1) * CT + tt; rwkv_issue(a, bh, tl, jq, L0); rwkv_issue(a, bh, tl + 32, jq, L1);
+            gcl = *(const GAS f32x4*)((const float*)(a.ws + WS_GD) + (size_t)(b * SEQ + (ch + 2) * CT - 1) * DR + cc); }
+        __syncthreads();
+        f32x4 zacc[2], yacc[2], hadd[2], tacc[2];
+        const f32x4 zero4 = (f32x4){0.f, 0.f, 0.f, 0.f};
+#pragma unroll
+        for (int e = 0; e < 2; ++e) { const int idx = 2 * w + e, i0 = 16 * (idx >> 2), j0 = 16 * (idx & 3);
+            const int ti = i0 + lr, sj = j0 + 4 * lq;
+            f32x4 lb = mm64(zero4, BT, j0, AH, i0, lr, lq), t0;
+#pragma unroll
+            for (int r = 0; r < 4; ++r) { lb[r] = (sj + r < ti) ? lb[r] : 0.f; t0[r] = (sj + r == ti) ? 1.0f : lb[r]; }
+            st_tile(PA, i0, j0, lb, lr, lq); st_tile(TA, i0, j0, t0, lr, lq); tacc[e] = t0;
+            f32x4 lbt = mm64(zero4, AH, j0, BT, i0, lr, lq);
+#pragma unroll
+            for (int r = 0; r < 4; ++r) lbt[r] = (ti < sj + r) ? lbt[r] : 0.f;
+            st_tile(PTA, i0, j0, lbt, lr, lq);
+            f32x4 lk = mm64(zero4, KT, j0, AH, i0, lr, lq), mk = mm64(zero4, KT, j0, RH, i0, lr, lq), mb = mm64(zero4, BT, j0, RH, i0, lr, lq);
+#pragma unroll
+            for (int r = 0; r < 4; ++r) { lk[r] = (sj + r < ti) ? lk[r] : 0.f; mk[r] = (sj + r <= ti) ? mk[r] : 0.f; mb[r] = (sj + r <= ti) ? mb[r] : 0.f; }
+            st_tile(LK, i0, j0, lk, lr, lq); st_tile(MK, i0, j0, mk, lr, lq); st_tile(MB, i0, j0, mb, lr, lq);
+        }
+        __syncthreads();
+#pragma unroll
+        for (int e = 0; e < 2; ++e) { const int idx = 2 * w + e, i0 = 16 * (idx >> 2), j0 = 16 * (idx & 3);
+            zacc[e] = mm64(zero4, LK, j0, VT, i0, lr, lq); yacc[e] = mm64(zero4, MK, j0, VT, i0, lr, lq); hadd[e] = mm64(zero4, KHT, j0, VT, i0, lr, lq);
+            st_tile(PB, i0, j0, mm64(zero4, PTA, j0, PA, i0, lr, lq), lr, lq); st_tile(PTB, i0, j0, mm64(zero4, PA, j0, PTA, i0, lr, lq), lr, lq);
+        }
+        __syncthreads();
+#pragma unroll
+        for (int e = 0; e < 2; ++e) { const int idx = 2 * w + e, i0 = 16 * (idx >> 2), j0 = 16 * (idx & 3);
+            st_tile(PA, i0, j0, mm64(zero4, PTB, j0, PB, i0, lr, lq), lr, lq); st_tile(PTA, i0, j0, mm64(zero4, PB, j0, PTB, i0, lr, lq), lr, lq);
+            tacc[e] = mm64(tacc[e], PTB, j0, TA, i0, lr, lq); st_tile(TB, i0, j0, tacc[e], lr, lq);
+            zacc[e] = mm64(zacc[e], AH, j0, HT, i0, lr, lq); st_tile(ZT, i0, j0, zacc[e], lr, lq);
+        }
+        __syncthreads();
+#pragma unroll
+        for (int e = 0; e < 2; ++e) { const int idx = 2 * w + e, i0 = 16 * (idx >> 2), j0 = 16 * (idx & 3);
+            st_tile(PB, i0, j0, mm64(zero4, PTA, j0, PA, i0, lr, lq), lr, lq); st_tile(PTB, i0, j0, mm64(zero4, PA, j0, PTA, i0, lr, lq), lr, lq);
+            tacc[e] = mm64(tacc[e], PTA, j0, TB, i0, lr, lq); st_tile(TA, i0, j0, tacc[e], lr, lq);
+        }
+        __syncthreads();
+#pragma unroll
+        for (int e = 0; e < 2; ++e) { const int idx = 2 * w + e, i0 = 16 * (idx >> 2), j0 = 16 * (idx & 3);
+            st_tile(PA, i0, j0, mm64(zero4, PTB, j0, PB, i0, lr, lq), lr, lq); st_tile(PTA, i0, j0, mm64(zero4, PB, j0, PTB, i0, lr, lq), lr, lq);
+            tacc[e] = mm64(tacc[e], PTB, j0, TA, i0, lr, lq); st_tile(TB, i0, j0, tacc[e], lr, lq);
+        }
+        __syncthreads();
+#pragma unroll
+        for (int e = 0; e < 2; ++e) { const int idx = 2 * w + e, i0 = 16 * (idx >> 2), j0 = 16 * (idx & 3);
+            st_tile(PB, i0, j0, mm64(zero4, PTA, j0, PA, i0, lr, lq), lr, lq); st_tile(PTB, i0, j0, mm64(zero4, PA, j0, PTA, i0, lr, lq), lr, lq);
+            tacc[e] = mm64(tacc[e], PTA, j0, TB, i0, lr, lq); st_tile(TA, i0, j0, tacc[e], lr, lq);
+        }
+        __syncthreads();
+#pragma unroll
+        for (int e = 0; e < 2; ++e) { const int idx = 2 * w + e, i0 = 16 * (idx >> 2), j0 = 16 * (idx & 3);
+            tacc[e] = mm64(tacc[e], PTB, j0, TA, i0, lr, lq); st_tile(TB, i0, j0, tacc[e], lr, lq);
+        }
+        __syncthreads();
+#pragma unroll
+        for (int e = 0; e < 2; ++e) { const int idx = 2 * w + e, i0 = 16 * (idx >> 2), j0 = 16 * (idx & 3);
+            st_tile(UT, i0, j0, mm64(zero4, TB, j0, ZT, i0, lr, lq), lr, lq);
+        }
+        __syncthreads();
+#pragma unroll
+        for (int e = 0; e < 2; ++e) { const int idx = 2 * w + e, i0 = 16 * (idx >> 2), j0 = 16 * (idx & 3);
+            yacc[e] = mm64(yacc[e], RH, j0, HT, i0, lr, lq); yacc[e] = mm64(yacc[e], MB, j0, UT, i0, lr, lq);
+#pragma unroll
+            for (int r = 0; r < 4; ++r) YB[(j0 + 4 * lq + r) * 64 + i0 + lr] = yacc[e][r];
+            const f32x4 gc4 = *(const LAS f32x4*)(GC + j0 + 4 * lq);
+            hacc[e] = hacc[e] * gc4 + hadd[e]; hacc[e] = mm64(hacc[e], BHT, j0, UT, i0, lr, lq);
+        }
+        __syncthreads();
+#pragma unroll
+        for (int e = 0; e < 2; ++e) { const int idx = 2 * w + e, i0 = 16 * (idx >> 2), j0 = 16 * (idx & 3); st_tile(HT, i0, j0, hacc[e], lr, lq); }
+        { const f32x4 lng = *(const GAS f32x4*)(a.in[22] + cc), lnb = *(const GAS f32x4*)(a.in[23] + cc);
+#pragma unroll
+          for (int h2 = 0; h2 < 2; ++h2) { const int t = tt + 32 * h2, tg = b * SEQ + ch * CT + t;
+            const f32x4 y = *(const LAS f32x4*)(YB + t * 64 + 4 * jq);
             const float mean = red16((y.x + y.y) + (y.z + y.w)) * (1.0f / 64.0f);
             const f32x4 dy = y - mean;
             const float var = red16((dy.x * dy.x + dy.y * dy.y) + (dy.z * dy.z + dy.w * dy.w)) * (1.0f / 64.0f);
             const float rs = 1.0f / sqrtf(var + 64e-5f);
-            const f32x4 vv = *(LAS f32x4*)(buf + (pc & 1) * CH_F + tt * 384 + 320 + 4 * jq);
-            const float rk = RK[(pc & 1) * TC + tt];
-            const f32x4 g = unpack4(*(const GAS v2u*)((const bf16*)(a.ws + WS_GG) + (size_t)t * DR + cc));
+            const LAS bf16* vp = VT + (4 * jq) * MS + t;
+            const f32x4 vv = (f32x4){__uint_as_float((unsigned)vp[0] << 16), __uint_as_float((unsigned)vp[MS] << 16), __uint_as_float((unsigned)vp[2 * MS] << 16), __uint_as_float((unsigned)vp[3 * MS] << 16)};
+            const float rk = RK[t];
+            const f32x4 g = unpack4(*(const GAS v2u*)((const bf16*)(a.ws + WS_GG) + (size_t)tg * DR + cc));
             const f32x4 o = (dy * rs * lng + lnb + vv * rk) * g;
-            v2u w; w.x = pk2(o.x, o.y); w.y = pk2(o.z, o.w);
-            *(GAS v2u*)((bf16*)(a.ws + WS_MIX) + (size_t)t * DM + DL + cc) = w; }
-        if (ch == NCH) break;
-        if (ch + 1 < NCH) rwkv_issue(a, bh, ch + 1, tid, L);
-        __syncthreads();
-        const LAS float* B = buf + (ch & 1) * CH_F + 8 * kq;
-#pragma unroll 4
-        for (int s = 0; s < TC; ++s) { const LAS float* q = B + s * 384;
-            const f32x4 r0 = *(const LAS f32x4*)(q), r1 = *(const LAS f32x4*)(q + 4), d0 = *(const LAS f32x4*)(q + 64), d1 = *(const LAS f32x4*)(q + 68);
-            const f32x4 k0 = *(const LAS f32x4*)(q + 128), k1 = *(const LAS f32x4*)(q + 132), a0 = *(const LAS f32x4*)(q + 192), a1 = *(const LAS f32x4*)(q + 196);
-            const f32x4 b0 = *(const LAS f32x4*)(q + 256), b1 = *(const LAS f32x4*)(q + 260);
-            const float vv = q[320 - 8 * kq + v];
-            float sa = (st[0] * a0.x + st[1] * a0.y) + (st[2] * a0.z + st[3] * a0.w) + (st[4] * a1.x + st[5] * a1.y) + (st[6] * a1.z + st[7] * a1.w);
-            sa = red8(sa);
-            st[0] = st[0] * d0.x + (sa * b0.x + vv * k0.x); st[1] = st[1] * d0.y + (sa * b0.y + vv * k0.y); st[2] = st[2] * d0.z + (sa * b0.z + vv * k0.z); st[3] = st[3] * d0.w + (sa * b0.w + vv * k0.w);
-            st[4] = st[4] * d1.x + (sa * b1.x + vv * k1.x); st[5] = st[5] * d1.y + (sa * b1.y + vv * k1.y); st[6] = st[6] * d1.z + (sa * b1.z + vv * k1.z); st[7] = st[7] * d1.w + (sa * b1.w + vv * k1.w);
-            float y = (st[0] * r0.x + st[1] * r0.y) + (st[2] * r0.z + st[3] * r0.w) + (st[4] * r1.x + st[5] * r1.y) + (st[6] * r1.z + st[7] * r1.w);
-            y = red8(y);
-            if (kq == 0) YB[s * 64 + v] = y;
-        }
-    }
-    __syncthreads();
+            v2u ow; ow.x = pk2(o.x, o.y); ow.y = pk2(o.z, o.w);
+            *(GAS v2u*)((bf16*)(a.ws + WS_MIX) + (size_t)tg * DM + DL + cc) = ow; } }
+        __syncthreads();
+    }
 }
 
 constexpr int I_WGU = (DM / 64) * (2 * DFF / 32);
@@ -669,43 +773,48 @@
     if (N_LAUNCHES == 1) bar = xcd_barrier_post((unsigned*)(ctl + CW_BAR), (volatile LAS unsigned*)(F.lds + MISC_OFF) + 8);
     const int lo = args.ph_lo, hi = args.ph_hi;
 #define IN(k) (lo <= (k) && (k) < hi)
+#define REPB(k) for (int rep_ = 0; rep_ < ((k) == PROBE_PHASE ? PROBE_REPS : 1); ++rep_)
+#define REPE(k) if ((k) == PROBE_PHASE && rep_ + 1 < PROBE_REPS) xcd_barrier(bar);
 #define SEAM(k) do { if (IN(k) && IN((k) + 1)) xcd_barrier(bar); } while (0)
     typedef pg8::bf16_t b16;
 
-    if (IN(0)) { p0_prologue(args, F); } SEAM(0);
-    if (IN(1)) { norm_phase<0>(args, F); } SEAM(1);
-    if (IN(2)) {
+    if (IN(0)) REPB(0) { p0_prologue(args, F); REPE(0) } SEAM(0);
+    if (IN(1)) REPB(1) { norm_phase<0>(args, F); REPE(1) } SEAM(1);
+    if (IN(2)) REPB(2) {
         pg8::Gemm g{(const b16*)(ws + WS_H), (const b16*)(ws + WS_WIN), DM, DM, DM, 0, 0}; pg8::StaticOrder S; S.init(M, INWP, F.G, (int)blockIdx.x);
         pg8::EpiP E{(b16*)(ws + WS_P), INWP};
         pg8::gemm_phase<pg8::EpiP, pg8::StaticOrder, true>(F.lds + RING_OFF, g, S, E);
+        REPE(2)
     } SEAM(2);
-    if (IN(3)) { prep_phase(args, F); } SEAM(3);
+    if (IN(3)) REPB(3) { prep_phase(args, F); REPE(3) } SEAM(3);
     if (IN(4)) {
-        { pg8::Gemm g{(const b16*)(ws + WS_U), (const b16*)(ws + WS_LRUW), DL, 256, 256, 256, 512 * 256}; pg8::LruOrder S{F.G, (int)blockIdx.x};
+        REPB(40) { pg8::Gemm g{(const b16*)(ws + WS_U), (const b16*)(ws + WS_LRUW), DL, 256, 256, 256, 512 * 256}; pg8::LruOrder S{F.G, (int)blockIdx.x};
           pg8::EpiLru E{(const b16*)(ws + WS_U), args.in[9], args.in[11], args.in[12], (b16*)(ws + WS_HLOC), (b16*)(ws + WS_PCUM), (float*)(ws + WS_SEG), (float*)(ws + WS_SEG) + (size_t)NSEG * DL};
-          pg8::gemm_phase<pg8::EpiLru, pg8::LruOrder, false>(F.lds + RING_OFF, g, S, E); }
-        { pg8::Gemm g{(const b16*)(ws + WS_AL), (const b16*)(ws + WS_LORAW), LK, LK, LK, 0, 0}; pg8::StaticOrder S; S.init(M, 3072, F.G, (int)blockIdx.x);
-          pg8::EpiLora E{(float*)(ws + WS_DEC), (float*)(ws + WS_AA), (b16*)(ws + WS_GG), args.in[14], args.in[16]};
-          pg8::gemm_phase<pg8::EpiLora, pg8::StaticOrder, true>(F.lds + RING_OFF, g, S, E); }
+          pg8::gemm_phase<pg8::EpiLru, pg8::LruOrder, false>(F.lds + RING_OFF, g, S, E); REPE(40) }
+        REPB(41) { pg8::Gemm g{(const b16*)(ws + WS_AL), (const b16*)(ws + WS_LORAW), LK, LK, LK, 0, 0}; pg8::StaticOrder S; S.init(M, 3072, F.G, (int)blockIdx.x);
+          pg8::EpiLora E{(float*)(ws + WS_GD), (float*)(ws + WS_AA), (b16*)(ws + WS_GG), args.in[14], args.in[16]};
+          pg8::gemm_phase<pg8::EpiLora, pg8::StaticOrder, true>(F.lds + RING_OFF, g, S, E); REPE(41) }
     } SEAM(4);
-    if (IN(5)) { if (blockIdx.x < 64) rwkv_phase(args, F); else p5_other(args, F); } SEAM(5);
-    if (IN(6)) {
+    if (IN(5)) REPB(5) { if (blockIdx.x < 64) rwkv_phase(args, F); else p5_other(args, F); REPE(5) } SEAM(5);
+    if (IN(6)) REPB(6) {
         pg8::Gemm g{(const b16*)(ws + WS_MIX), (const b16*)(ws + WS_WOUT), DM, DM, DM, 0, 0}; pg8::StaticOrder S; S.init(M, DM, F.G, (int)blockIdx.x);
         pg8::EpiRes E{args.in[0], args.out, (const float*)(ws + WS_MOD) + 2 * DM, DM, NMODC};
         pg8::gemm_phase<pg8::EpiRes, pg8::StaticOrder, false>(F.lds + RING_OFF, g, S, E);
+        REPE(6)
     } SEAM(6);
-    if (IN(7)) { norm_phase<1>(args, F); } SEAM(7);
-    if (IN(8)) {
+    if (IN(7)) REPB(7) { norm_phase<1>(args, F); REPE(7) } SEAM(7);
+    if (IN(8)) REPB(8) {
         pg8::Gemm g{(const b16*)(ws + WS_H), (const b16*)(ws + WS_WGU), DM, DM, DM, 0, 0}; pg8::StaticOrder S; S.init(M, 2 * DFF, F.G, (int)blockIdx.x);
         pg8::EpiSwiglu E{(b16*)(ws + WS_P), DFF};
         pg8::gemm_phase<pg8::EpiSwiglu, pg8::StaticOrder, true>(F.lds + RING_OFF, g, S, E);
+        REPE(8)
     } SEAM(8);
-    if (IN(9)) {
+    if (IN(9)) REPB(9) {
         pg8::Gemm g{(const b16*)(ws + WS_P), (const b16*)(ws + WS_WDN), DFF, DFF, DFF, 0, 0}; pg8::StaticOrder S; S.init(M, DM, F.G, (int)blockIdx.x);
         pg8::EpiRes E{args.out, args.out, (const float*)(ws + WS_MOD) + 5 * DM, DM, NMODC};
         pg8::gemm_phase<pg8::EpiRes, pg8::StaticOrder, false>(F.lds + RING_OFF, g, S, E);
     } SEAM(9);
-    if (IN(10)) { norm_phase<2>(args, F); }
+    if (IN(10)) REPB(10) { norm_phase<2>(args, F); }
 #undef IN
 #undef SEAM
 }
```

After: 1.282 ms. 19.5% less time.
